# Performance work log

Measured on AMD Instinct MI355X. Metric: run time of the kernel, lower is better.

Reference implementation:

```python
"""One layer of a hybrid decoder trunk with sandwich RMSNorm.

Token-mixing sub-layer: parallel branches with learned gates (Griffin/Hawk style merge).
  h = RMSNorm_pre(x); one combined input projection h @ w_in whose columns are split into
  [RWKV-7 r,k,v + decay / in-context-rate / gate low-rank downs | S5 input u | two per-channel gates].
  Branch A: RWKV-7 time mixing (data-dependent decay, vector-valued delta-rule state).
  Branch B: S5 diagonal complex SSM over channel groups of 16, 64 complex states per group,
            ZOH discretisation, associative scan, Re(C s) + D u, then GELU + sigmoid GLU.
  Each branch -> D_MODEL via its own projection, merged as sigmoid(gA)*A + sigmoid(gB)*B,
  then one output projection; post-RMSNorm output added to the residual.
Channel sub-layer: gated MLP with a causal depthwise conv (width 3) between up-projection and
  activation; sandwich RMSNorm.
Input x: (BATCH, SEQ, D_MODEL) float32; output: (BATCH, SEQ, D_MODEL).
"""
import math
import jax, jax.numpy as jnp
from jax import lax

D_MODEL = 1024
BATCH = 8
SEQ = 4096
DEPTH = 1

RWKV_WIDTH = D_MODEL // 2
RWKV_HEAD = 64
RWKV_HEADS = RWKV_WIDTH // RWKV_HEAD
DECAY_RANK = 64
AAA_RANK = 64
GATE_RANK = 128
RWKV_SPLITS = (RWKV_WIDTH, 2 * RWKV_WIDTH, 3 * RWKV_WIDTH,
               3 * RWKV_WIDTH + DECAY_RANK, 3 * RWKV_WIDTH + DECAY_RANK + AAA_RANK)
N_RWKV_COLS = 3 * RWKV_WIDTH + DECAY_RANK + AAA_RANK + GATE_RANK
LNX_EPS = 64e-5
S5_WIDTH = D_MODEL // 2
S5_GROUP = 16
S5_GROUPS = S5_WIDTH // S5_GROUP
S5_STATE = 64
STEP_MIN = 1e-3
STEP_MAX = 1e-1
N_IN_COLS = N_RWKV_COLS + S5_WIDTH + 2 * D_MODEL
D_FF = 256 * ((8 * D_MODEL // 3 + 255) // 256)
CONV_WIDTH = 3
NORM_EPS = 1e-6


def rms_norm(x, g):
    xf = x.astype(jnp.float32)
    y = xf * lax.rsqrt(jnp.mean(xf * xf, axis=-1, keepdims=True) + NORM_EPS)
    return y.astype(x.dtype) * g


def token_shift(p, mu):
    prev = jnp.pad(p, ((0, 0), (1, 0), (0, 0)))[:, :-1]
    return p + (prev - p) * mu


def wkv7_scan(r, decay, k, v, a_vec, b_vec):
    bsz, _, nh, n = r.shape

    def step(S, inp):
        r_t, w_t, k_t, v_t, a_t, b_t = inp
        sa = jnp.einsum('bhij,bhj->bhi', S, a_t)
        S = (S * w_t[:, :, None, :] + sa[..., None] * b_t[:, :, None, :]
             + v_t[..., None] * k_t[:, :, None, :])
        return S, jnp.einsum('bhij,bhj->bhi', S, r_t)

    xs = tuple(jnp.moveaxis(t, 1, 0) for t in (r, decay, k, v, a_vec, b_vec))
    S0 = jnp.zeros((bsz, nh, n, n), jnp.float32)
    _, ys = lax.scan(step, S0, xs)
    return jnp.moveaxis(ys, 0, 1)


def rwkv7_branch(p, mu, w0, w2, a0, a2, g2, k_k, k_a, r_k, lnx_w, lnx_b):
    dtype = p.dtype
    f32 = jnp.float32
    bsz, L, _ = p.shape
    p = token_shift(p.astype(f32), mu.astype(f32))
    r, k, v, wd, ad, gd = jnp.split(p, RWKV_SPLITS, axis=-1)
    w = -jax.nn.softplus(-(w0 + jnp.tanh(wd) @ w2)) - 0.5
    decay = jnp.exp(-jnp.exp(w))
    a = jax.nn.sigmoid(a0 + ad @ a2)
    g = jax.nn.sigmoid(gd) @ g2
    hs = (bsz, L, RWKV_HEADS, RWKV_HEAD)
    kk = (k * k_k).reshape(hs)
    kk = kk / jnp.maximum(jnp.linalg.norm(kk, axis=-1, keepdims=True), 1e-12)
    k = k * (1.0 + (a - 1.0) * k_a)
    rh, kh, vh = r.reshape(hs), k.reshape(hs), v.reshape(hs)
    ah = a.reshape(hs)
    y = wkv7_scan(rh, decay.reshape(hs), kh, vh, -kk, kk * ah)
    mean = jnp.mean(y, axis=-1, keepdims=True)
    var = jnp.mean(jnp.square(y - mean), axis=-1, keepdims=True)
    y = ((y - mean) * lax.rsqrt(var + LNX_EPS)).reshape(bsz, L, RWKV_WIDTH) * lnx_w + lnx_b
    bonus = jnp.sum(rh * kh * r_k, axis=-1, keepdims=True) * vh
    y = (y + bonus.reshape(bsz, L, RWKV_WIDTH)) * g
    return y.astype(dtype)


def s5_combine(left, right):
    a_i, b_i = left
    a_j, b_j = right
    return a_j * a_i, a_j * b_i + b_j


def s5_branch(u, a_re, a_im, b_re, b_im, c_re, c_im, d, log_step, w_glu, b_glu):
    f32 = jnp.float32
    bsz, L, _ = u.shape
    lam = lax.complex(a_re.astype(f32), a_im.astype(f32))
    dt = jnp.exp(log_step.astype(f32))[:, None]
    a_bar = jnp.exp(lam * dt)
    b_bar = ((a_bar - 1.0) / lam)[..., None] * lax.complex(b_re.astype(f32), b_im.astype(f32))
    c = lax.complex(c_re.astype(f32), c_im.astype(f32))
    ug = u.astype(f32).reshape(bsz, L, S5_GROUPS, S5_GROUP)
    bu = jnp.einsum('gpc,blgc->blgp', b_bar, ug.astype(jnp.complex64))
    a_elems = jnp.broadcast_to(a_bar, (1, L, S5_GROUPS, S5_STATE))
    _, states = lax.associative_scan(s5_combine, (a_elems, bu), axis=1)
    y = jnp.real(jnp.einsum('gcp,blgp->blgc', c, states)) + d.astype(f32).reshape(S5_GROUPS, S5_GROUP) * ug
    y = jax.nn.gelu(y.reshape(bsz, L, S5_WIDTH)).astype(u.dtype)
    return y * jax.nn.sigmoid(y @ w_glu + b_glu)


def conv_ffn(h, w_up, conv_w, conv_b, w_down):
    L = h.shape[1]
    z = h @ w_up
    zp = jnp.pad(z, ((0, 0), (CONV_WIDTH - 1, 0), (0, 0)))
    z = conv_b + sum(conv_w[j] * zp[:, j:j + L] for j in range(CONV_WIDTH))
    gate, val = jnp.split(z, 2, axis=-1)
    return (jax.nn.gelu(gate) * val) @ w_down


def setup_inputs(seed: int = 0) -> dict:
    key = jax.random.key(seed)
    ks = jax.random.split(key, 40)
    f32 = jnp.float32
    Ld, W, G, P, C, F = DEPTH, RWKV_WIDTH, S5_GROUPS, S5_STATE, S5_GROUP, D_FF

    def nrm(k, shape, scale):
        return jax.random.normal(k, shape, f32) * scale

    def gain(k, shape):
        return 1.0 + 0.05 * jax.random.normal(k, shape, f32)

    n = jnp.arange(P, dtype=f32)
    return {
        'x': nrm(ks[0], (BATCH, SEQ, D_MODEL), 1.0),
        'norm_mix_pre': gain(ks[1], (Ld, D_MODEL)),
        'norm_mix_post': gain(ks[2], (Ld, D_MODEL)),
        'norm_ffn_pre': gain(ks[3], (Ld, D_MODEL)),
        'norm_ffn_post': gain(ks[4], (Ld, D_MODEL)),
        'w_in': nrm(ks[5], (Ld, D_MODEL, N_IN_COLS), D_MODEL ** -0.5),
        'b_gate': nrm(ks[6], (Ld, 2 * D_MODEL), 0.02),
        'rwkv_shift_mu': jax.random.uniform(ks[7], (Ld, N_RWKV_COLS), f32, 0.0, 1.0),
        'rwkv_w0': jax.random.uniform(ks[8], (Ld, W), f32, -6.0, -1.0),
        'rwkv_w2': nrm(ks[9], (Ld, DECAY_RANK, W), 0.1 * DECAY_RANK ** -0.5),
        'rwkv_a0': nrm(ks[10], (Ld, W), 0.1),
        'rwkv_a2': nrm(ks[11], (Ld, AAA_RANK, W), 0.1 * AAA_RANK ** -0.5),
        'rwkv_g2': nrm(ks[12], (Ld, GATE_RANK, W), GATE_RANK ** -0.5),
        'rwkv_k_k': 0.85 + 0.05 * jax.random.normal(ks[13], (Ld, W), f32),
        'rwkv_k_a': gain(ks[14], (Ld, W)),
        'rwkv_r_k': nrm(ks[15], (Ld, RWKV_HEADS, RWKV_HEAD), 0.3),
        'rwkv_lnx_w': gain(ks[16], (Ld, W)),
        'rwkv_lnx_b': nrm(ks[17], (Ld, W), 0.02),
        's5_a_re': -0.5 + 0.01 * jax.random.normal(ks[18], (Ld, G, P), f32),
        's5_a_im': math.pi * n + 0.01 * jax.random.normal(ks[19], (Ld, G, P), f32),
        's5_b_re': nrm(ks[20], (Ld, G, P, C), (2 * C) ** -0.5),
        's5_b_im': nrm(ks[21], (Ld, G, P, C), (2 * C) ** -0.5),
        's5_c_re': nrm(ks[22], (Ld, G, C, P), P ** -0.5),
        's5_c_im': nrm(ks[23], (Ld, G, C, P), P ** -0.5),
        's5_d': nrm(ks[24], (Ld, S5_WIDTH), 1.0),
        's5_log_step': jax.random.uniform(ks[25], (Ld, G), f32, math.log(STEP_MIN), math.log(STEP_MAX)),
        's5_w_glu': nrm(ks[26], (Ld, S5_WIDTH, S5_WIDTH), S5_WIDTH ** -0.5),
        's5_b_glu': nrm(ks[27], (Ld, S5_WIDTH), 0.02),
        'w_branch_rwkv': nrm(ks[28], (Ld, W, D_MODEL), W ** -0.5),
        'w_branch_s5': nrm(ks[29], (Ld, S5_WIDTH, D_MODEL), S5_WIDTH ** -0.5),
        'w_out': nrm(ks[30], (Ld, D_MODEL, D_MODEL), D_MODEL ** -0.5),
        'ffn_w_up': nrm(ks[31], (Ld, D_MODEL, 2 * F), D_MODEL ** -0.5),
        'ffn_conv_w': nrm(ks[32], (Ld, CONV_WIDTH, 2 * F), CONV_WIDTH ** -0.5),
        'ffn_conv_b': nrm(ks[33], (Ld, 2 * F), 0.02),
        'ffn_w_down': nrm(ks[34], (Ld, F, D_MODEL), F ** -0.5),
    }


def reference(x, norm_mix_pre, norm_mix_post, norm_ffn_pre, norm_ffn_post, w_in, b_gate,
              rwkv_shift_mu, rwkv_w0, rwkv_w2, rwkv_a0, rwkv_a2, rwkv_g2, rwkv_k_k, rwkv_k_a,
              rwkv_r_k, rwkv_lnx_w, rwkv_lnx_b, s5_a_re, s5_a_im, s5_b_re, s5_b_im, s5_c_re,
              s5_c_im, s5_d, s5_log_step, s5_w_glu, s5_b_glu, w_branch_rwkv, w_branch_s5, w_out,
              ffn_w_up, ffn_conv_w, ffn_conv_b, ffn_w_down):
    for l in range(DEPTH):
        h = rms_norm(x, norm_mix_pre[l])
        proj = h @ w_in[l]
        p_rwkv = proj[..., :N_RWKV_COLS]
        u_s5 = proj[..., N_RWKV_COLS:N_RWKV_COLS + S5_WIDTH]
        gates = jax.nn.sigmoid(proj[..., N_RWKV_COLS + S5_WIDTH:] + b_gate[l])
        g_rwkv, g_s5 = jnp.split(gates, 2, axis=-1)
        o_rwkv = rwkv7_branch(p_rwkv, rwkv_shift_mu[l], rwkv_w0[l], rwkv_w2[l], rwkv_a0[l],
                              rwkv_a2[l], rwkv_g2[l], rwkv_k_k[l], rwkv_k_a[l], rwkv_r_k[l],
                              rwkv_lnx_w[l], rwkv_lnx_b[l]) @ w_branch_rwkv[l]
        o_s5 = s5_branch(u_s5, s5_a_re[l], s5_a_im[l], s5_b_re[l], s5_b_im[l], s5_c_re[l],
                         s5_c_im[l], s5_d[l], s5_log_step[l], s5_w_glu[l], s5_b_glu[l]) @ w_branch_s5[l]
        mixed = (g_rwkv * o_rwkv + g_s5 * o_s5) @ w_out[l]
        x = x + rms_norm(mixed, norm_mix_post[l])
        h = rms_norm(x, norm_ffn_pre[l])
        f = conv_ffn(h, ffn_w_up[l], ffn_conv_w[l], ffn_conv_b[l], ffn_w_down[l])
        x = x + rms_norm(f, norm_ffn_post[l])
    return x
```

## Files before the change

### kernel.hip

```cpp
#include <hip/hip_runtime.h>
#include <cstdio>
#include <cstdint>

#define LAS __attribute__((address_space(3)))
#define GAS __attribute__((address_space(1)))
typedef unsigned short bf16_t;
typedef short bf16x8 __attribute__((ext_vector_type(8)));
typedef float f32x4 __attribute__((ext_vector_type(4)));
typedef float f32x2 __attribute__((ext_vector_type(2)));
typedef unsigned u32x4 __attribute__((ext_vector_type(4)));
typedef unsigned u32x2 __attribute__((ext_vector_type(2)));
typedef GAS unsigned gu32;

constexpr int T = 32768, SEQ = 4096, NB = 8, D = 1024, NIN = 4352, NRW = 1792, RW = 512, FF = 2816, FH = 1408;
constexpr int NHEAD = 8, HD = 64, NCH = 64  , NUNIT = NB * NHEAD * NCH;
constexpr int S5G = 32, S5ROWS = T / 16, UGLD = 384;

constexpr size_t MiB = 1u << 20;
constexpr size_t WS_CTL = 0, CTL_ZERO_BYTES = 1 * MiB;
constexpr size_t WS_WIN = 1 * MiB;
constexpr size_t WS_WUP = WS_WIN + (size_t)NIN * D * 2;
constexpr size_t WS_WDN = WS_WUP + (size_t)2 * FF * D * 2;
constexpr size_t WS_WOUT = WS_WDN + (size_t)D * FF * 2;
constexpr size_t WS_WBRS = WS_WOUT + (size_t)D * D * 2;
constexpr size_t WS_WGLU = WS_WBRS + (size_t)D * D * 2;
constexpr size_t WS_W2T = WS_WGLU + (size_t)RW * RW * 2;
constexpr size_t WS_A2T = WS_W2T + (size_t)RW * 64 * 2;
constexpr size_t WS_G2T = WS_A2T + (size_t)RW * 64 * 2;
constexpr size_t WS_B1A = WS_G2T + (size_t)RW * 128 * 2;
constexpr size_t WS_B1B = WS_B1A + (size_t)S5G * 256 * 256 * 2;
constexpr size_t WS_AL = WS_B1B + (size_t)S5G * 256 * 384 * 2;
constexpr size_t WS_WEND = WS_AL + (size_t)S5G * 64 * 2 * 4;
static_assert(WS_WEND <= 44 * MiB, "weights region");
constexpr size_t WS_XN = 44 * MiB;
constexpr size_t WS_QRT = 44 * MiB, WS_WYT = 76 * MiB;
constexpr size_t WS_MERGED = 44 * MiB, WS_H2 = 44 * MiB, WS_F = 44 * MiB;
constexpr size_t WS_PR = 108 * MiB;
constexpr size_t WS_MIXED = 304 * MiB, WS_STAT1 = 368 * MiB;
constexpr size_t WS_ACT = 108 * MiB;
constexpr size_t WS_STAT2 = 284 * MiB;
constexpr size_t WS_UG = 220 * MiB;
constexpr size_t WS_GATES = 268 * MiB;
constexpr size_t WS_SLOC = 396 * MiB, WS_YSP = 396 * MiB;
constexpr size_t WS_GBUF = 428 * MiB;
constexpr size_t WS_BONUS = 460 * MiB;
constexpr size_t WS_VT = 461 * MiB;
constexpr size_t WS_LRSCR = 493 * MiB;
constexpr size_t WS_Z = 336 * MiB;
constexpr size_t WS_END = 512 * MiB;
constexpr size_t DO_H = 0, DO_GT = 36 * MiB, DO_SST = 96 * MiB, DO_YRS = 0;
constexpr int GLD = 72;

constexpr int CW_BAR = 4096, CW_HF = 32768, CW_XNQ = 64;
constexpr size_t WS_HZ = 290 * MiB, HZ_BYTES = (size_t)2816 * 4 * 2 * 32 * 8;

constexpr int RING_BYTES = 131072, LDSCTL_OFF = RING_BYTES, MISC_OFF = LDSCTL_OFF + 320, XTRA_OFF = LDSCTL_OFF + 1024, LDS_BYTES = 155648;
constexpr int NWAVES = 8;

#define RLX_AGENT __ATOMIC_RELAXED, __HIP_MEMORY_SCOPE_AGENT
#define LDS_WAIT() asm volatile("s_waitcnt lgkmcnt(0)" ::: "memory")
#define VM_WAIT() asm volatile("s_waitcnt vmcnt(0)" ::: "memory")

typedef __bf16 bf16x2_t __attribute__((ext_vector_type(2)));
__device__ __forceinline__ unsigned cvt_pk_bf16(float lo, float hi) { const f32x2 v = {lo, hi}; return __builtin_bit_cast(unsigned, __builtin_convertvector(v, bf16x2_t)); }
__device__ __forceinline__ float bf_lo(unsigned w) { return __uint_as_float(w << 16); }
__device__ __forceinline__ float bf_hi(unsigned w) { return __uint_as_float(w & 0xffff0000u); }
__device__ __forceinline__ float bf1(bf16_t h) { return __uint_as_float((unsigned)h << 16); }
__device__ __forceinline__ float fexp(float x) { return __builtin_amdgcn_exp2f(x * 1.44269504089f); }
__device__ __forceinline__ float fsigmoid(float x) { return __builtin_amdgcn_rcpf(1.0f + __builtin_amdgcn_exp2f(-1.44269504089f * x)); }
__device__ __forceinline__ float ftanh(float x) { return 1.0f - 2.0f * __builtin_amdgcn_rcpf(1.0f + __builtin_amdgcn_exp2f(2.88539008178f * x)); }
__device__ __forceinline__ float fgelu(float x) { const float u = 0.7978845608f * (x + 0.044715f * x * x * x); return x * fsigmoid(2.0f * u); }
__device__ __forceinline__ void unpack8(u32x4 w, float (&f)[8]) { f[0] = bf_lo(w.x); f[1] = bf_hi(w.x); f[2] = bf_lo(w.y); f[3] = bf_hi(w.y); f[4] = bf_lo(w.z); f[5] = bf_hi(w.z); f[6] = bf_lo(w.w); f[7] = bf_hi(w.w); }
__device__ __forceinline__ u32x4 pack8(const float (&f)[8]) { u32x4 w; w.x = cvt_pk_bf16(f[0], f[1]); w.y = cvt_pk_bf16(f[2], f[3]); w.z = cvt_pk_bf16(f[4], f[5]); w.w = cvt_pk_bf16(f[6], f[7]); return w; }
__device__ __forceinline__ float wave_sum(float v) {
#pragma unroll
    for (int o = 1; o < 64; o <<= 1) v += __shfl_xor(v, o);
    return v;
}

#define XB_TMO      128
#define XB_XCNT(j)  (256  + 64 * (j))
#define XB_XSUB(j)  (1280 + 64 * (j))
#define XB_XGEN(j)  (2304 + 64 * (j))
#define XB_TOP      3328
#define XB_TOPGEN   3392
#define XCD_BAR_WORDS 3456
#define XB_SPIN_CAP (1u << 18)
__device__ __forceinline__ unsigned xb_ld(unsigned* p)              { return __hip_atomic_load(p, __ATOMIC_RELAXED, __HIP_MEMORY_SCOPE_AGENT); }
__device__ __forceinline__ unsigned xb_add(unsigned* p, unsigned v) { return __hip_atomic_fetch_add(p, v, __ATOMIC_RELAXED, __HIP_MEMORY_SCOPE_AGENT); }
__device__ __forceinline__ unsigned xb_xcc_id() { return (unsigned)__builtin_amdgcn_s_getreg((3 << 11) | 20) & 0xFu; }
#define XB_SPIN(cond, bar) do { unsigned _sp = 0; while (cond) { __builtin_amdgcn_s_sleep(1); \
    if ((++_sp & 255u) == 0u) { if (xb_ld(&(bar)[XB_TMO])) break; if (_sp > XB_SPIN_CAP) { atomicAdd(&(bar)[XB_TMO], 1u); break; } } } } while (0)
struct XcdBarrier { unsigned* bar; unsigned x; volatile LAS unsigned* st; };
__device__ __forceinline__ XcdBarrier xcd_barrier_post(unsigned* bar, volatile LAS unsigned* st) {
    XcdBarrier b; b.bar = bar; b.x = xb_xcc_id(); b.st = st;
    if (threadIdx.x == 0) (void)xb_add(&bar[XB_XCNT(b.x)], 1u);
    return b;
}
__device__ __forceinline__ void xcd_barrier_complete(unsigned* bar, unsigned x, unsigned& nloc, unsigned& nx) {
    const unsigned G = gridDim.x * gridDim.y * gridDim.z;
    unsigned sum, cnt, mine, sp = 0u;
    for (;;) {
        sum = 0u; cnt = 0u; mine = 0u;
#pragma unroll
        for (unsigned j = 0; j < 16; ++j) { const unsigned c = xb_ld(&bar[XB_XCNT(j)]); sum += c; cnt += (c > 0u) ? 1u : 0u; mine = (j == x) ? c : mine; }
        if (sum == G) break;
        __builtin_amdgcn_s_sleep(1);
        if ((++sp & 255u) == 0u) { if (xb_ld(&bar[XB_TMO])) break; if (sp > XB_SPIN_CAP) { atomicAdd(&bar[XB_TMO], 1u); break; } }
    }
    nloc = mine > 0u ? mine : 1u; nx = cnt > 0u ? cnt : 1u;
}
__device__ __forceinline__ void xcd_barrier(const XcdBarrier& b) {
    asm volatile("s_waitcnt vmcnt(0)" ::: "memory");
    __syncthreads();
    if (threadIdx.x == 0) {
        unsigned* bar = b.bar;
        __builtin_amdgcn_s_waitcnt(0);
        unsigned nloc = b.st[0], nx = b.st[1];
        if (nloc == 0u) { xcd_barrier_complete(bar, b.x, nloc, nx); b.st[0] = nloc; b.st[1] = nx; }
        const unsigned old = xb_add(&bar[XB_XSUB(b.x)], 1u);
        const unsigned gen = old / nloc;
        if (old + 1u == (gen + 1u) * nloc) {
            __builtin_amdgcn_fence(__ATOMIC_RELEASE, "agent");
            asm volatile("s_waitcnt vmcnt(0)" ::: "memory");
            const unsigned og = xb_add(&bar[XB_TOP], 1u);
            const unsigned tg = og / nx;
            if (og + 1u == (tg + 1u) * nx) xb_add(&bar[XB_TOPGEN], 1u);
            else XB_SPIN(xb_ld(&bar[XB_TOPGEN]) == tg, bar);
            __builtin_amdgcn_fence(__ATOMIC_ACQUIRE, "agent");
            xb_add(&bar[XB_XGEN(b.x)], 1u);
            asm volatile("s_waitcnt vmcnt(0)" ::: "memory");
        } else {
            XB_SPIN(xb_ld(&bar[XB_XGEN(b.x)]) == gen, bar);
            __builtin_amdgcn_fence(__ATOMIC_ACQUIRE, "agent");
            asm volatile("s_waitcnt vmcnt(0)" ::: "memory");
        }
    }
    __syncthreads();
}

namespace pg8 {
constexpr int BM = 256, BK = 64, HALF = 128, HTB = HALF * BK * 2, STAGE_BYTES = 8 * HTB, NXCD = 8, WGM = 8;
__host__ __device__ __forceinline__ int lds_byte(int r, int c) { const int st = (r >> 4) * 2 + (c >> 5), rr = r & 15, cc = c & 31, ob = rr * 64 + cc * 2; return st * 1024 + (ob ^ (((ob >> 9) & 1) << 5)); }
__host__ __device__ __forceinline__ void stage_rc(int b, int& R, int& C) { const int st = b / 1024, sb = b % 1024, swz = sb ^ (((sb >> 9) & 1) << 5); R = (st >> 1) * 16 + swz / 64; C = (st & 1) * 32 + (swz % 64) / 2; }
__host__ __device__ __forceinline__ int perm32(int rho) { const int n = rho >> 4, i = rho & 15; return 8 * (i >> 2) + 4 * n + (i & 3); }

struct Unit { const char* a; const char* b; int pm, pn; };
struct Gemm { int K, lda, ldb, amode; };

struct StaticOrder {
    const bf16_t* A; const bf16_t* Bt; int lda, ldb;
    int nM, nN, nwg, G, c; size_t tstepA;
    __device__ void init(const bf16_t* A_, const bf16_t* Bt_, int lda_, int ldb_, int M, int N, int G_, int c_) { A = A_; Bt = Bt_; lda = lda_; ldb = ldb_; nM = M / BM; nN = N / BM; nwg = nM * nN; G = G_; c = c_; tstepA = (size_t)BM * lda * 2; }
    __device__ bool next(int i, Unit& u) const {
        const long L = (long)i * G + c; if (L >= nwg) return false;
        int wgid = (int)L; { const int q = nwg / NXCD, r = nwg % NXCD, xcd = wgid % NXCD, off = wgid / NXCD; wgid = (xcd < r ? xcd * (q + 1) : r * (q + 1) + (xcd - r) * q) + off; }
        const int nig = WGM * nN, gid = wgid / nig, fm = gid * WGM, gsz = (nM - fm) < WGM ? (nM - fm) : WGM;
        u.pm = fm + ((wgid % nig) % gsz); u.pn = (wgid % nig) / gsz;
        u.a = (const char*)A + (size_t)u.pm * tstepA; u.b = (const char*)Bt + (size_t)u.pn * BM * ldb * 2; return true;
    }
};

template <class Epi, class Sched, bool ALIGN_EPI = false, bool SP2 = true>
__device__ __forceinline__ void gemm_phase(LAS unsigned char* lds, const Gemm g, const Sched& S, const Epi& E, const int tid) {
    const int wid = __builtin_amdgcn_readfirstlane(tid >> 6), lane = tid & 63, wr = wid >> 2, wc = wid & 3, fr = lane & 15, fq = lane >> 4;
    const int K = g.K, nt = K / BK;
    unsigned voffA[2], voffB[2];
#pragma unroll
    for (int i = 0; i < 2; ++i) { int R, C; stage_rc(tid * 16 + i * 8192, R, C); const int Rb = Epi::PERM ? ((R & ~31) + perm32(R & 31)) : R;
        voffA[i] = g.amode ? (unsigned)((((C >> 4) * S5ROWS + (R >> 4)) * 256 + (R & 15) * 16 + (C & 15)) * 2) : (unsigned)(R * g.lda + C) * 2u; voffB[i] = (unsigned)(Rb * g.ldb + C) * 2u; }
    const size_t kstepB = (size_t)(BK * 2), kstepA = g.amode ? (size_t)4 * S5ROWS * 256 * 2 : (size_t)(BK * 2);
    const size_t hstepA = g.amode ? (size_t)8 * 256 * 2 : (size_t)HALF * g.lda * 2, hstepB = (size_t)HALF * g.ldb * 2;
    const unsigned ldsw = (unsigned)wid * 1024u;
    const int aoff = lds_byte(wr * 64 + fr, fq * 8), boff = lds_byte(wc * 32 + fr, fq * 8);
#define PG8_SA(b, h) (((b) * 2 + (h)) * HTB)
#define PG8_SB(b, h) ((4 + (b) * 2 + (h)) * HTB)
#define PG8_STAGE(bufoff, gbase, voff) do { _Pragma("unroll") for (int _i = 0; _i < 2; ++_i) \
        __builtin_amdgcn_global_load_lds((const unsigned*)((const char*)(gbase) + (voff)[_i]), (LAS unsigned*)(lds + (bufoff) + ldsw + _i * 8192), 16, 0, 0); } while (0)
#define PG8_LDA(dst, b, h) do { _Pragma("unroll") for (int m = 0; m < 4; ++m) _Pragma("unroll") for (int k = 0; k < 2; ++k) dst[m][k] = *(const LAS bf16x8*)(lds + PG8_SA(b, h) + aoff + m * 2048 + k * 1024); } while (0)
#define PG8_LDB(dst, b, h) do { _Pragma("unroll") for (int n = 0; n < 2; ++n) _Pragma("unroll") for (int k = 0; k < 2; ++k) dst[n][k] = *(const LAS bf16x8*)(lds + PG8_SB(b, h) + boff + n * 2048 + k * 1024); } while (0)
#define PG8_MMA(ai, bj, At, Bt) do { __builtin_amdgcn_s_setprio(1); _Pragma("unroll") for (int m = 0; m < 4; ++m) _Pragma("unroll") for (int n = 0; n < 2; ++n) _Pragma("unroll") for (int k = 0; k < 2; ++k) \
        acc[ai][bj][m][n] = __builtin_amdgcn_mfma_f32_16x16x32_bf16(Bt[n][k], At[m][k], acc[ai][bj][m][n], 0, 0, 0); __builtin_amdgcn_s_setprio(0); } while (0)
#define PG8_WAIT_V(n) asm volatile("s_waitcnt vmcnt(" #n ")" ::: "memory")
#define PG8_WAIT_L(n) asm volatile("s_waitcnt lgkmcnt(" #n ")" ::: "memory")
#define PG8_BAR __builtin_amdgcn_s_barrier()
#define PG8_SCHED __builtin_amdgcn_sched_barrier(0)
    Unit cur, nxt; int ui = 0;
    if (!S.next(0, cur)) return;
    f32x4 acc[2][2][4][2];
#pragma unroll
    for (int a = 0; a < 2; ++a)
#pragma unroll
        for (int b = 0; b < 2; ++b)
#pragma unroll
            for (int m = 0; m < 4; ++m)
#pragma unroll
                for (int n = 0; n < 2; ++n) acc[a][b][m][n] = (f32x4){0.f, 0.f, 0.f, 0.f};
    bf16x8 At[4][2], B0[2][2], B1[2][2];
    const char* cA = cur.a; const char* cB = cur.b;
    static_assert(SP2, "only the SP2 loop is kept");
    PG8_STAGE(PG8_SB(0, 0), cB, voffB); PG8_STAGE(PG8_SB(0, 1), cB + hstepB, voffB); PG8_STAGE(PG8_SA(0, 0), cA, voffA); PG8_STAGE(PG8_SA(0, 1), cA + hstepA, voffA);
    if (wr == 1) PG8_BAR;
    PG8_WAIT_V(2); PG8_BAR;
    PG8_STAGE(PG8_SB(1, 0), cB + kstepB, voffB); PG8_STAGE(PG8_SA(1, 0), cA + kstepA, voffA); PG8_STAGE(PG8_SB(1, 1), cB + hstepB + kstepB, voffB);
    PG8_WAIT_V(6); PG8_BAR;
    for (;;) {
        const bool has_next = S.next(ui + 1, nxt);
        const char* nA = has_next ? nxt.a : cA; const char* nB = has_next ? nxt.b : cB;
#pragma unroll 1
        for (int t = 0; t < nt; t += 2) {
            if constexpr (Epi::HAS_MID) { if (t == E.mid_t) { E.mid(acc, cur, wr, wc, fr, fq); PG8_SCHED; } }
            const bool last = (t == nt - 2);
            const char* a1 = cA + (size_t)(t + 1) * kstepA;
            const char* a2 = last ? nA : cA + (size_t)(t + 2) * kstepA; const char* b2 = last ? nB : cB + (size_t)(t + 2) * kstepB;
            const char* a3 = a2 + kstepA; const char* b3 = b2 + kstepB;
            PG8_LDB(B0, 0, 0); PG8_LDB(B1, 0, 1); PG8_SCHED; PG8_LDA(At, 0, 0); PG8_STAGE(PG8_SA(1, 1), a1 + hstepA, voffA);
            PG8_WAIT_V(8); PG8_WAIT_L(0); PG8_BAR; PG8_MMA(0, 0, At, B0); PG8_MMA(0, 1, At, B1); PG8_BAR; PG8_SCHED;
            PG8_LDA(At, 0, 1); PG8_STAGE(PG8_SB(0, 0), b2, voffB); PG8_STAGE(PG8_SB(0, 1), b2 + hstepB, voffB); PG8_STAGE(PG8_SA(0, 0), a2, voffA);
            PG8_WAIT_V(8); PG8_WAIT_L(0); PG8_BAR; PG8_MMA(1, 0, At, B0); PG8_MMA(1, 1, At, B1); PG8_BAR; PG8_SCHED;
            PG8_LDB(B0, 1, 0); PG8_LDB(B1, 1, 1); PG8_SCHED; PG8_LDA(At, 1, 0); PG8_STAGE(PG8_SA(0, 1), a2 + hstepA, voffA);
            PG8_WAIT_V(8); PG8_WAIT_L(0); PG8_BAR; PG8_MMA(0, 0, At, B0); PG8_MMA(0, 1, At, B1); PG8_BAR; PG8_SCHED;
            PG8_LDA(At, 1, 1); PG8_STAGE(PG8_SB(1, 0), b3, voffB); PG8_STAGE(PG8_SB(1, 1), b3 + hstepB, voffB); PG8_STAGE(PG8_SA(1, 0), a3, voffA);
            PG8_WAIT_V(8); PG8_WAIT_L(0); PG8_BAR; PG8_MMA(1, 0, At, B0); PG8_MMA(1, 1, At, B1); PG8_BAR; PG8_SCHED;
        }
        if constexpr (ALIGN_EPI) { if (wr == 0) PG8_BAR; }
        E(acc, cur, wr, wc, fr, fq);
        if (!has_next) break;
#pragma unroll
        for (int a = 0; a < 2; ++a)
#pragma unroll
            for (int b = 0; b < 2; ++b)
#pragma unroll
                for (int m = 0; m < 4; ++m)
#pragma unroll
                    for (int n = 0; n < 2; ++n) acc[a][b][m][n] = (f32x4){0.f, 0.f, 0.f, 0.f};
        cur = nxt; cA = nA; cB = nB; ++ui;
        if constexpr (ALIGN_EPI) { if (wr == 1) PG8_BAR; }
    }
    PG8_WAIT_V(0);
    if constexpr (!ALIGN_EPI) { if (wr == 0) PG8_BAR; }
    PG8_BAR;
#undef PG8_SA
#undef PG8_SB
#undef PG8_STAGE
#undef PG8_LDA
#undef PG8_LDB
#undef PG8_MMA
#undef PG8_WAIT_V
#undef PG8_WAIT_L
#undef PG8_BAR
#undef PG8_SCHED
}

template <class F> struct EpiGen8 {
    static constexpr bool PERM = true, HAS_MID = false; F f; int mid_t;
    __device__ __forceinline__ void mid(f32x4 (&)[2][2][4][2], const Unit&, int, int, int, int) const {}
    __device__ __forceinline__ void operator()(const f32x4 (&acc)[2][2][4][2], const Unit& u, int wr, int wc, int fr, int fq) const {
#pragma unroll
        for (int ai = 0; ai < 2; ++ai)
#pragma unroll
            for (int m = 0; m < 4; ++m) { const int r = ai * HALF + wr * 64 + m * 16 + fr;
#pragma unroll
                for (int bj = 0; bj < 2; ++bj) f(u, r, bj * HALF + wc * 32 + 8 * fq, acc[ai][bj][m][0], acc[ai][bj][m][1]);
                if constexpr (F::PIN) __builtin_amdgcn_sched_barrier(0); }
    }
};
}

typedef const float* cfp_t;
typedef __attribute__((address_space(4))) const cfp_t* InTab;
struct Frame {
    LAS unsigned char* lds;
    volatile LAS unsigned* MISC;
    gu32* ctl;
    int tid, lane, wave, vcu, G;
    unsigned char* ws; unsigned char* dout; unsigned char* ws0; unsigned char* dout0;
    InTab in;
};
enum { I_X = 0, I_NMPRE, I_NMPOST, I_NFPRE, I_NFPOST, I_WIN, I_BGATE, I_MU, I_W0, I_W2, I_A0, I_A2, I_G2, I_KK, I_KA, I_RK, I_LNW, I_LNB,
       I_SARE, I_SAIM, I_SBRE, I_SBIM, I_SCRE, I_SCIM, I_SD, I_SLOG, I_WGLU, I_BGLU, I_WBR, I_WBS, I_WOUT, I_WUP, I_CONVW, I_CONVB, I_WDN };

__device__ __forceinline__ void p0_transpose_item(const float* W, int ldw, int k0, int src0, bf16_t* WT, int ldt, int drow0, int koff, const float* kscale, LAS float* scr, int lane) {
    const int q = lane & 7, rb = lane >> 3;
    f32x4 v[8]; float sc[8];
#pragma unroll
    for (int i = 0; i < 8; ++i) { const int kk = 8 * i + rb; v[i] = __builtin_nontemporal_load((const f32x4*)(W + (size_t)(k0 + kk) * ldw + src0 + 4 * q)); sc[i] = kscale ? kscale[k0 + kk] : 1.0f; }
#pragma unroll
    for (int i = 0; i < 8; ++i) { const int kk = 8 * i + rb; LAS float* d = scr + kk * 33 + 4 * q; d[0] = v[i].x * sc[i]; d[1] = v[i].y * sc[i]; d[2] = v[i].z * sc[i]; d[3] = v[i].w * sc[i]; }
    LDS_WAIT(); asm volatile("" ::: "memory");
    const int c = lane & 7;
#pragma unroll
    for (int j = 0; j < 4; ++j) { const int n = (lane >> 3) + 8 * j; const LAS float* s = scr + (8 * c) * 33 + n;
        u32x4 o; o.x = cvt_pk_bf16(s[0 * 33], s[1 * 33]); o.y = cvt_pk_bf16(s[2 * 33], s[3 * 33]); o.z = cvt_pk_bf16(s[4 * 33], s[5 * 33]); o.w = cvt_pk_bf16(s[6 * 33], s[7 * 33]);
        *(GAS u32x4*)(WT + (size_t)(drow0 + n) * ldt + koff + k0 + 8 * c) = o; }
    LDS_WAIT(); asm volatile("" ::: "memory");
}
struct TrMat { int in_idx, K, N, ldt, koff, kind; size_t dst; int scale_idx; };
__device__ __forceinline__ void p0_do_matrix(Frame& F, const TrMat& mtx, int r, LAS float* scr) {
    const int nblk = mtx.N / 32, kb = r / nblk, nb = r % nblk;
    int src0 = 32 * nb;
    if (mtx.kind == 1) {
        const int pn = (32 * nb) >> 8, within = (32 * nb) & 255;
        src0 = (within < 128 ? 0 : FF - 128) + 128 * pn + within;
    }
    p0_transpose_item(F.in[mtx.in_idx], mtx.N, 64 * kb, src0, (bf16_t*)(F.ws + mtx.dst), mtx.ldt, 32 * nb, mtx.koff, mtx.scale_idx >= 0 ? F.in[mtx.scale_idx] : nullptr, scr, F.lane);
}
__device__ __forceinline__ void p0_s5_group(Frame& F, int g) {
    LAS float* pwr = (LAS float*)(F.lds);
    LAS float* pwi = pwr + 17 * 64;
    LAS float* bbr = pwi + 17 * 64;
    LAS float* bbi = bbr + 1024;
    LAS float* cre = bbi + 1024;
    LAS float* cim = cre + 1024;
    LAS float* kk = cim + 1024;
    const float dt = expf(F.in[I_SLOG][g]);
    for (int idx = F.tid; idx < 17 * 64; idx += 512) { const int k = idx >> 6, p = idx & 63;
        const float are = F.in[I_SARE][g * 64 + p], aim = F.in[I_SAIM][g * 64 + p];
        const float mag = expf((float)k * are * dt); float sn, cs; sincosf((float)k * aim * dt, &sn, &cs);
        pwr[idx] = mag * cs; pwi[idx] = mag * sn; }
    for (int idx = F.tid; idx < 1024; idx += 512) { cre[idx] = F.in[I_SCRE][g * 1024 + idx]; cim[idx] = F.in[I_SCIM][g * 1024 + idx]; }
    __syncthreads();
    for (int idx = F.tid; idx < 1024; idx += 512) { const int p = idx >> 4;
        const float are = F.in[I_SARE][g * 64 + p], aim = F.in[I_SAIM][g * 64 + p];
        const float nr = pwr[64 + p] - 1.0f, ni = pwi[64 + p];
        const float den = 1.0f / (are * are + aim * aim);
        const float qr = (nr * are + ni * aim) * den, qi = (ni * are - nr * aim) * den;
        const float br = F.in[I_SBRE][g * 1024 + idx], bi = F.in[I_SBIM][g * 1024 + idx];
        bbr[idx] = qr * br - qi * bi; bbi[idx] = qr * bi + qi * br; }
    __syncthreads();
    {
        const int kc = F.tid & 255, ph = F.tid >> 8, k = kc >> 4, c = kc & 15; float s[16];
#pragma unroll
        for (int e = 0; e < 16; ++e) s[e] = 0.f;
        for (int p = 32 * ph; p < 32 * ph + 32; ++p) { const float cr_ = cre[c * 64 + p], ci_ = cim[c * 64 + p], pr_ = pwr[k * 64 + p], pi_ = pwi[k * 64 + p];
            const float xr = cr_ * pr_ - ci_ * pi_, xi = cr_ * pi_ + ci_ * pr_;
#pragma unroll
            for (int e4 = 0; e4 < 4; ++e4) { const f32x4 br = *(LAS const f32x4*)(bbr + p * 16 + 4 * e4), bi = *(LAS const f32x4*)(bbi + p * 16 + 4 * e4);
#pragma unroll
                for (int e = 0; e < 4; ++e) s[4 * e4 + e] += xr * br[e] - xi * bi[e]; } }
        LAS float* part = kk + 4096;
        if (ph == 1) {
#pragma unroll
            for (int e4 = 0; e4 < 4; ++e4) *(LAS f32x4*)(part + kc * 16 + 4 * e4) = (f32x4){s[4 * e4], s[4 * e4 + 1], s[4 * e4 + 2], s[4 * e4 + 3]}; }
        __syncthreads();
        if (ph == 0) {
#pragma unroll
            for (int e4 = 0; e4 < 4; ++e4) { const f32x4 o = *(LAS const f32x4*)(part + kc * 16 + 4 * e4);
#pragma unroll
                for (int e = 0; e < 4; ++e) { float v = s[4 * e4 + e] + o[e]; if (k == 0 && c == 4 * e4 + e) v += F.in[I_SD][g * 16 + c]; kk[kc * 16 + 4 * e4 + e] = v; } } }
    }
    __syncthreads();
    bf16_t* B1b = (bf16_t*)(F.ws + WS_B1B) + (size_t)g * 256 * 384;
    for (int idx = F.tid; idx < 256 * 48; idx += 512) { const int n = idx / 48, j = idx - n * 48, t = n >> 4, c = n & 15; float v[8];
        if (j < 32) { const int tau = j >> 1, cp0 = (j & 1) * 8; const int ko = (t >= tau ? t - tau : 0) * 256 + c * 16 + cp0; const float m = (t >= tau) ? 1.f : 0.f;
            const f32x4 a0 = *(LAS const f32x4*)(kk + ko), a1 = *(LAS const f32x4*)(kk + ko + 4);
#pragma unroll
            for (int e = 0; e < 4; ++e) { v[e] = a0[e] * m; v[4 + e] = a1[e] * m; } }
        else { const int p0 = (j - 32) * 4; const f32x4 cr4 = *(LAS const f32x4*)(cre + c * 64 + p0), ci4 = *(LAS const f32x4*)(cim + c * 64 + p0), pr4 = *(LAS const f32x4*)(pwr + (t + 1) * 64 + p0), pi4 = *(LAS const f32x4*)(pwi + (t + 1) * 64 + p0);
#pragma unroll
            for (int q = 0; q < 4; ++q) { v[2 * q] = cr4[q] * pr4[q] - ci4[q] * pi4[q]; v[2 * q + 1] = -(cr4[q] * pi4[q] + ci4[q] * pr4[q]); } }
        *(u32x4*)(B1b + (size_t)n * 384 + 8 * j) = pack8(v); }
    bf16_t* B1a = (bf16_t*)(F.ws + WS_B1A) + (size_t)g * 256 * 256;
    for (int idx = F.tid; idx < 256 * 32; idx += 512) { const int n = idx >> 5, j = idx & 31; float v[8];
#pragma unroll
        for (int e = 0; e < 8; ++e) v[e] = 0.f;
        if (n < 128) { const int p = n >> 1, tau = j >> 1, cp0 = (j & 1) * 8; const float pr_ = pwr[(15 - tau) * 64 + p], pi_ = pwi[(15 - tau) * 64 + p];
            const f32x4 r0 = *(LAS const f32x4*)(bbr + p * 16 + cp0), r1 = *(LAS const f32x4*)(bbr + p * 16 + cp0 + 4), i0 = *(LAS const f32x4*)(bbi + p * 16 + cp0), i1 = *(LAS const f32x4*)(bbi + p * 16 + cp0 + 4);
#pragma unroll
            for (int e = 0; e < 8; ++e) { const float br = e < 4 ? r0[e & 3] : r1[e & 3], bi = e < 4 ? i0[e & 3] : i1[e & 3]; v[e] = (n & 1) ? (pr_ * bi + pi_ * br) : (pr_ * br - pi_ * bi); } }
        *(u32x4*)(B1a + (size_t)n * 256 + 8 * j) = pack8(v); }
    float* aL = (float*)(F.ws + WS_AL) + g * 128;
    if (F.tid < 64) { aL[2 * F.tid] = pwr[16 * 64 + F.tid]; aL[2 * F.tid + 1] = pwi[16 * 64 + F.tid]; }
    __syncthreads();
}
#define DO_MAT(in_idx, K_, N_, ldt_, koff_, kind_, dst_, sc_) do { const TrMat mtx{in_idx, K_, N_, ldt_, koff_, kind_, dst_, sc_}; const int items = ((K_) / 64) * ((N_) / 32); \
        for (int it = gw; it < base + items; it += NGW) { if (it >= base) p0_do_matrix(F, mtx, it - base, scr); } base += items; } while (0)
__device__ __forceinline__ void p0_late_mats(Frame& F, int gw, int NGW) {
    LAS float* scr = (LAS float*)(F.lds + F.wave * 16384);
    int base = 0;
    DO_MAT(I_WUP, D, 2 * FF, D, 0, 1, WS_WUP, I_NFPRE); DO_MAT(I_WDN, FF, D, FF, 0, 0, WS_WDN, -1); DO_MAT(I_WOUT, D, D, D, 0, 0, WS_WOUT, -1);
    DO_MAT(I_WBR, RW, D, D, 0, 0, WS_WBRS, -1); DO_MAT(I_WBS, RW, D, D, RW, 0, WS_WBRS, -1); DO_MAT(I_WGLU, RW, RW, RW, 0, 0, WS_WGLU, -1);
}
__device__ __forceinline__ void p0_prologue(Frame& F) {
    const bool s5wg = F.vcu < S5G && F.G > S5G;
    if (F.vcu < S5G) p0_s5_group(F, F.vcu);
    if (!s5wg) {
        LAS float* scr = (LAS float*)(F.lds + F.wave * 16384);
        const int gw = (F.G > S5G ? F.vcu - S5G : F.vcu) * NWAVES + F.wave, NGW = (F.G > S5G ? F.G - S5G : F.G) * NWAVES;
        int base = 0;
        DO_MAT(I_WIN, D, NIN, D, 0, 0, WS_WIN, I_NMPRE);
        DO_MAT(I_W2, 64, RW, 64, 0, 0, WS_W2T, -1); DO_MAT(I_A2, 64, RW, 64, 0, 0, WS_A2T, -1); DO_MAT(I_G2, 128, RW, 128, 0, 0, WS_G2T, -1);
    }
    {
        bf16_t* XN = (bf16_t*)(F.ws + WS_XN);
        const int nch = T / 4, split = (F.G > S5G) ? nch / 2 : 0;
#pragma unroll 1
        for (int pass = 0; pass < 2; ++pass) {
            if (pass == 0 && (s5wg || split == 0)) continue;
            const int lo = pass == 0 ? 0 : split, hi = pass == 0 ? split : nch;
            const int gw = (pass == 0 ? F.vcu - S5G : F.vcu) * NWAVES + F.wave, NGW = (pass == 0 ? F.G - S5G : F.G) * NWAVES;
#pragma unroll 1
            for (int ch = lo + gw; ch < hi; ch += NGW) {
                const int m = 4 * ch;
                f32x4 v[4][4]; float s[4];
#pragma unroll
                for (int q = 0; q < 4; ++q) { const GAS f32x4* xr = (const GAS f32x4*)(F.in[I_X] + (size_t)(m + q) * D) + F.lane;
#pragma unroll
                    for (int j = 0; j < 4; ++j) v[q][j] = __builtin_nontemporal_load((const f32x4*)(xr + 64 * j)); }
#pragma unroll
                for (int q = 0; q < 4; ++q) { s[q] = 0.f;
#pragma unroll
                    for (int j = 0; j < 4; ++j) s[q] += (v[q][j].x * v[q][j].x + v[q][j].y * v[q][j].y) + (v[q][j].z * v[q][j].z + v[q][j].w * v[q][j].w); }
#pragma unroll
                for (int q = 0; q < 4; ++q) { const float r = 1.0f / sqrtf(wave_sum(s[q]) * (1.f / D) + 1e-6f);
                    GAS u32x2* o = (GAS u32x2*)(XN + (size_t)(m + q) * D) + F.lane;
#pragma unroll
                    for (int j = 0; j < 4; ++j) { u32x2 w; w.x = cvt_pk_bf16(v[q][j].x * r, v[q][j].y * r); w.y = cvt_pk_bf16(v[q][j].z * r, v[q][j].w * r); o[64 * j] = w; } }
            }
        }
    }
}

struct EpiInProj {
    static constexpr bool PERM = true, HAS_MID = false;
    bf16_t* PR; bf16_t* UG; bf16_t* GT; const float* bg; int mid_t;
    __device__ __forceinline__ void mid(f32x4 (&)[2][2][4][2], const pg8::Unit&, int, int, int, int) const {}
    __device__ __forceinline__ void operator()(const f32x4 (&acc)[2][2][4][2], const pg8::Unit& u, int wr, int wc, int fr, int fq) const {
        f32x4 b0[2], b1[2];
        if (u.pn >= 9) {
#pragma unroll
            for (int bj = 0; bj < 2; ++bj) { const int gc = (u.pn - 9) * 256 + bj * 128 + wc * 32 + 8 * fq; b0[bj] = *(const f32x4*)(bg + gc); b1[bj] = *(const f32x4*)(bg + gc + 4); } }
#pragma unroll
        for (int ai = 0; ai < 2; ++ai)
#pragma unroll
            for (int m = 0; m < 4; ++m) { const int row = u.pm * 256 + ai * 128 + wr * 64 + m * 16 + fr;
#pragma unroll
                for (int bj = 0; bj < 2; ++bj) { const int cl = bj * 128 + wc * 32 + 8 * fq; const f32x4 v0 = acc[ai][bj][m][0], v1 = acc[ai][bj][m][1]; u32x4 w;
                    if (u.pn < 7) { w.x = cvt_pk_bf16(v0[0], v0[1]); w.y = cvt_pk_bf16(v0[2], v0[3]); w.z = cvt_pk_bf16(v1[0], v1[1]); w.w = cvt_pk_bf16(v1[2], v1[3]);
                        *(u32x4*)(PR + (size_t)row * NRW + u.pn * 256 + cl) = w; }
                    else if (u.pn < 9) { const int cr = (u.pn - 7) * 256 + cl, g = cr >> 4, c0 = cr & 15;
                        w.x = cvt_pk_bf16(v0[0], v0[1]); w.y = cvt_pk_bf16(v0[2], v0[3]); w.z = cvt_pk_bf16(v1[0], v1[1]); w.w = cvt_pk_bf16(v1[2], v1[3]);
                        *(u32x4*)(UG + ((size_t)g * S5ROWS + (row >> 4)) * UGLD + (row & 15) * 16 + c0) = w; }
                    else { const int gc = (u.pn - 9) * 256 + cl;
                        w.x = cvt_pk_bf16(fsigmoid(v0[0] + b0[bj][0]), fsigmoid(v0[1] + b0[bj][1])); w.y = cvt_pk_bf16(fsigmoid(v0[2] + b0[bj][2]), fsigmoid(v0[3] + b0[bj][3]));
                        w.z = cvt_pk_bf16(fsigmoid(v1[0] + b1[bj][0]), fsigmoid(v1[1] + b1[bj][1])); w.w = cvt_pk_bf16(fsigmoid(v1[2] + b1[bj][2]), fsigmoid(v1[3] + b1[bj][3]));
                        __builtin_nontemporal_store(w, (u32x4*)(GT + ((size_t)(u.pm * 8 + (u.pn - 9)) << 16) + (((wr * 4 + wc) * 16 + (ai * 4 + m) * 2 + bj) << 9) + (fq * 16 + fr) * 8)); } }
                __builtin_amdgcn_sched_barrier(0); }
    }
};
struct FS5Out {
    static constexpr bool PIN = true;
    bf16_t* YSP;
    __device__ __forceinline__ void operator()(const pg8::Unit& u, int r, int cl, f32x4 v0, f32x4 v1) const {
        const int crow = u.pm * 256 + r; u32x4 w;
        w.x = cvt_pk_bf16(fgelu(v0[0]), fgelu(v0[1])); w.y = cvt_pk_bf16(fgelu(v0[2]), fgelu(v0[3])); w.z = cvt_pk_bf16(fgelu(v1[0]), fgelu(v1[1])); w.w = cvt_pk_bf16(fgelu(v1[2]), fgelu(v1[3]));
        *(u32x4*)(YSP + ((size_t)u.pn * S5ROWS + crow) * 256 + cl) = w;
    }
};
struct EpiGlu {
    static constexpr bool PERM = true, HAS_MID = false;
    const bf16_t* YSP; bf16_t* YS; const float* bglu; int mid_t;
    __device__ __forceinline__ void mid(f32x4 (&)[2][2][4][2], const pg8::Unit&, int, int, int, int) const {}
    __device__ __forceinline__ void operator()(const f32x4 (&acc)[2][2][4][2], const pg8::Unit& u, int wr, int wc, int fr, int fq) const {
        u32x4 yv[2][4][2]; f32x4 b0[2], b1[2];
#pragma unroll
        for (int bj = 0; bj < 2; ++bj) { const int col = u.pn * 256 + bj * 128 + wc * 32 + 8 * fq; b0[bj] = *(const f32x4*)(bglu + col); b1[bj] = *(const f32x4*)(bglu + col + 4); }
#pragma unroll
        for (int ai = 0; ai < 2; ++ai)
#pragma unroll
            for (int m = 0; m < 4; ++m)
#pragma unroll
                for (int bj = 0; bj < 2; ++bj) { const int row = u.pm * 256 + ai * 128 + wr * 64 + m * 16 + fr, col = u.pn * 256 + bj * 128 + wc * 32 + 8 * fq;
                    yv[ai][m][bj] = __builtin_nontemporal_load((const u32x4*)(YSP + ((size_t)(col >> 4) * S5ROWS + (row >> 4)) * 256 + (row & 15) * 16 + (col & 15))); }
#pragma unroll
        for (int ai = 0; ai < 2; ++ai)
#pragma unroll
            for (int m = 0; m < 4; ++m) {
#pragma unroll
                for (int bj = 0; bj < 2; ++bj) { const int row = u.pm * 256 + ai * 128 + wr * 64 + m * 16 + fr, col = u.pn * 256 + bj * 128 + wc * 32 + 8 * fq; float y[8]; unpack8(yv[ai][m][bj], y);
                    const f32x4 v0 = acc[ai][bj][m][0], v1 = acc[ai][bj][m][1]; u32x4 w;
                    w.x = cvt_pk_bf16(y[0] * fsigmoid(v0[0] + b0[bj][0]), y[1] * fsigmoid(v0[1] + b0[bj][1])); w.y = cvt_pk_bf16(y[2] * fsigmoid(v0[2] + b0[bj][2]), y[3] * fsigmoid(v0[3] + b0[bj][3]));
                    w.z = cvt_pk_bf16(y[4] * fsigmoid(v1[0] + b1[bj][0]), y[5] * fsigmoid(v1[1] + b1[bj][1])); w.w = cvt_pk_bf16(y[6] * fsigmoid(v1[2] + b1[bj][2]), y[7] * fsigmoid(v1[3] + b1[bj][3]));
                    *(u32x4*)(YS + (size_t)row * D + RW + col) = w; }
                __builtin_amdgcn_sched_barrier(0); }
    }
};
struct FStore {
    static constexpr bool PIN = false;
    bf16_t* O; int ldc;
    __device__ __forceinline__ void operator()(const pg8::Unit& u, int r, int cl, f32x4 v0, f32x4 v1) const {
        u32x4 w; w.x = cvt_pk_bf16(v0[0], v0[1]); w.y = cvt_pk_bf16(v0[2], v0[3]); w.z = cvt_pk_bf16(v1[0], v1[1]); w.w = cvt_pk_bf16(v1[2], v1[3]);
        *(u32x4*)(O + (size_t)(u.pm * 256 + r) * ldc + u.pn * 256 + cl) = w;
    }
};
struct EpiMerge {
    static constexpr bool PERM = true, HAS_MID = true;
    const bf16_t* GT; bf16_t* O; int mid_t;
    __device__ __forceinline__ void mid(f32x4 (&acc)[2][2][4][2], const pg8::Unit& u, int wr, int wc, int fr, int fq) const {
        unsigned vo = (unsigned)((((wr * 4 + wc) * 16) << 9) + (fq * 16 + fr) * 8) * 2u; asm volatile("" : "+v"(vo));
        const char* gr = (const char*)(GT + ((size_t)(u.pm * 8 + u.pn) << 16)); const char* gs = (const char*)(GT + ((size_t)(u.pm * 8 + 4 + u.pn) << 16));
#pragma unroll
        for (int ai = 0; ai < 2; ++ai)
#pragma unroll
            for (int m = 0; m < 4; ++m) {
                u32x4 a[2], b[2];
#pragma unroll
                for (int bj = 0; bj < 2; ++bj) { const unsigned go = vo + (unsigned)((((ai * 4 + m) * 2 + bj) << 9) * 2); a[bj] = __builtin_nontemporal_load((const u32x4*)(gr + go)); b[bj] = __builtin_nontemporal_load((const u32x4*)(gs + go)); }
                __builtin_amdgcn_sched_barrier(0);
#pragma unroll
                for (int bj = 0; bj < 2; ++bj) {
                    const unsigned aw[4] = {a[bj].x, a[bj].y, a[bj].z, a[bj].w}, bw[4] = {b[bj].x, b[bj].y, b[bj].z, b[bj].w};
#pragma unroll
                    for (int h = 0; h < 4; ++h) {
                        acc[ai][bj][m][h >> 1][2 * (h & 1)] *= bf_lo(aw[h]) * __builtin_amdgcn_rcpf(bf_lo(bw[h]));
                        acc[ai][bj][m][h >> 1][2 * (h & 1) + 1] *= bf_hi(aw[h]) * __builtin_amdgcn_rcpf(bf_hi(bw[h])); } }
                __builtin_amdgcn_sched_barrier(0);
            }
    }
    __device__ __forceinline__ void operator()(const f32x4 (&acc)[2][2][4][2], const pg8::Unit& u, int wr, int wc, int fr, int fq) const {
        const size_t lo = ((size_t)((wr * 4 + wc) * 16) << 9) + (fq * 16 + fr) * 8;
        const bf16_t* gs = GT + ((size_t)(u.pm * 8 + 4 + u.pn) << 16) + lo;
        u32x4 gv[2][4][2];
#pragma unroll
        for (int ai = 0; ai < 2; ++ai)
#pragma unroll
            for (int m = 0; m < 4; ++m)
#pragma unroll
                for (int bj = 0; bj < 2; ++bj) gv[ai][m][bj] = __builtin_nontemporal_load((const u32x4*)(gs + (((ai * 4 + m) * 2 + bj) << 9)));
#pragma unroll
        for (int ai = 0; ai < 2; ++ai)
#pragma unroll
            for (int m = 0; m < 4; ++m) {
#pragma unroll
                for (int bj = 0; bj < 2; ++bj) { const int row = u.pm * 256 + ai * 128 + wr * 64 + m * 16 + fr, col = u.pn * 256 + bj * 128 + wc * 32 + 8 * fq; float g[8]; unpack8(gv[ai][m][bj], g);
                    const f32x4 v0 = acc[ai][bj][m][0], v1 = acc[ai][bj][m][1]; u32x4 w;
                    w.x = cvt_pk_bf16(v0[0] * g[0], v0[1] * g[1]); w.y = cvt_pk_bf16(v0[2] * g[2], v0[3] * g[3]); w.z = cvt_pk_bf16(v1[0] * g[4], v1[1] * g[5]); w.w = cvt_pk_bf16(v1[2] * g[6], v1[3] * g[7]);
                    *(u32x4*)(O + (size_t)row * D + col) = w; }
                __builtin_amdgcn_sched_barrier(0); }
    }
};
struct UpOrder {
    const bf16_t* H2; const bf16_t* Wt; int G, c;
    __device__ bool next(int i, pg8::Unit& u) const {
        constexpr int nM = NB * 16, nN = 22, nwg = nM * nN;
        const long L = (long)i * G + c; if (L >= nwg) return false;
        int wgid = (int)L; { const int q = nwg / 8, r = nwg % 8, xcd = wgid % 8, off = wgid / 8; wgid = (xcd < r ? xcd * (q + 1) : r * (q + 1) + (xcd - r) * q) + off; }
        const int nig = 8 * nN, gid = wgid / nig, fm = gid * 8, gsz = (nM - fm) < 8 ? (nM - fm) : 8;
        u.pm = fm + ((wgid % nig) % gsz); u.pn = (wgid % nig) / gsz;
        u.a = (const char*)H2 + ((size_t)u.pm * 256 * D) * 2; u.b = (const char*)(Wt + (size_t)u.pn * 256 * D); return true;
    }
};
template <int CTRL> __device__ __forceinline__ unsigned dppu(unsigned v) { return (unsigned)__builtin_amdgcn_update_dpp(0, (int)v, CTRL, 0xf, 0xf, true); }
template <int CTRL> __device__ __forceinline__ unsigned dppk(unsigned keep, unsigned v) { return (unsigned)__builtin_amdgcn_update_dpp((int)keep, (int)v, CTRL, 0xf, 0xf, false); }
struct EpiConvAct {
    static constexpr bool PERM = true, HAS_MID = false;
    bf16_t* ACT; const float* cw; const float* cb; LAS unsigned* EX; unsigned long long* HZ; unsigned* tmo; int mid_t;
    __device__ __forceinline__ void mid(f32x4 (&)[2][2][4][2], const pg8::Unit&, int, int, int, int) const {}
    __device__ __forceinline__ void operator()(f32x4 (&acc)[2][2][4][2], const pg8::Unit& u, int wr, int wc, int fr, int fq) const {
        const int b = u.pm >> 4, k = u.pm & 15, t0 = 256 * k;
        u32x2 zp[2][2][4][2];
#pragma unroll
        for (int ai = 0; ai < 2; ++ai)
#pragma unroll
            for (int bj = 0; bj < 2; ++bj)
#pragma unroll
                for (int m = 0; m < 4; ++m)
#pragma unroll
                    for (int n = 0; n < 2; ++n) { const f32x4 v = acc[ai][bj][m][n]; u32x2 w; w.x = cvt_pk_bf16(v[0], v[1]); w.y = cvt_pk_bf16(v[2], v[3]); zp[ai][bj][m][n] = w; }
        if (fr >= 14) {
#pragma unroll
            for (int ai = 0; ai < 2; ++ai)
#pragma unroll
                for (int bj = 0; bj < 2; ++bj)
#pragma unroll
                    for (int n = 0; n < 2; ++n) *(LAS u32x2*)(EX + (((wc * 4 + 2 * ai + wr) * 2 + (fr - 14)) * 32 + bj * 16 + fq * 4 + n * 2)) = zp[ai][bj][3][n]; }
        if (wr == 1 && k < 15 && fr >= 14) {
            unsigned long long* hz = HZ + ((size_t)(u.pm * 22 + u.pn) * 8 + wc * 2 + (fr - 14)) * 32;
#pragma unroll
            for (int bj = 0; bj < 2; ++bj)
#pragma unroll
                for (int n = 0; n < 2; ++n) { __hip_atomic_store(hz + bj * 16 + fq * 4 + n * 2, (1ull << 32) | zp[1][bj][3][n].x, RLX_AGENT); __hip_atomic_store(hz + bj * 16 + fq * 4 + n * 2 + 1, (1ull << 32) | zp[1][bj][3][n].y, RLX_AGENT); }
        }
        asm volatile("s_waitcnt lgkmcnt(0)" ::: "memory"); __builtin_amdgcn_s_barrier(); asm volatile("" ::: "memory");
        const int ch0 = u.pn * 128 + wc * 32 + 8 * fq;
        f32x4 wg[2][3], wv[2][3], bg[2], bv[2];
#pragma unroll
        for (int n = 0; n < 2; ++n) {
#pragma unroll
            for (int j = 0; j < 3; ++j) { wg[n][j] = *(const f32x4*)(cw + (size_t)j * 2 * FF + ch0 + 4 * n); wv[n][j] = *(const f32x4*)(cw + (size_t)j * 2 * FF + FF + ch0 + 4 * n); }
            bg[n] = *(const f32x4*)(cb + ch0 + 4 * n); bv[n] = *(const f32x4*)(cb + FF + ch0 + 4 * n); }
#pragma unroll
        for (int gi = 1; gi <= 8; ++gi) {
            const int ai = (gi & 7) >> 2, m = gi & 3, blk = 2 * ai + wr;
            u32x2 pp[2][2];
#pragma unroll
            for (int bj = 0; bj < 2; ++bj)
#pragma unroll
                for (int n = 0; n < 2; ++n) { pp[bj][n].x = 0u; pp[bj][n].y = 0u; }
            if (m > 0) {
#pragma unroll
                for (int bj = 0; bj < 2; ++bj)
#pragma unroll
                    for (int n = 0; n < 2; ++n) pp[bj][n] = zp[ai][bj][m - 1][n];
            } else if (blk > 0) {
                if (fr >= 14) {
#pragma unroll
                    for (int bj = 0; bj < 2; ++bj)
#pragma unroll
                        for (int n = 0; n < 2; ++n) pp[bj][n] = *(LAS const u32x2*)(EX + (((wc * 4 + blk - 1) * 2 + (fr - 14)) * 32 + bj * 16 + fq * 4 + n * 2)); }
            } else if (k > 0) {
                if (fr >= 14) {
                    const unsigned long long* hz = HZ + ((size_t)((u.pm - 1) * 22 + u.pn) * 8 + wc * 2 + (fr - 14)) * 32;
#pragma unroll
                    for (int bj = 0; bj < 2; ++bj)
#pragma unroll
                        for (int n = 0; n < 2; ++n) { unsigned long long x0, x1; unsigned sp_ = 0;
                            for (;;) { x0 = __hip_atomic_load(hz + bj * 16 + fq * 4 + n * 2, RLX_AGENT); x1 = __hip_atomic_load(hz + bj * 16 + fq * 4 + n * 2 + 1, RLX_AGENT);
                                if ((x0 >> 32) == 1ull && (x1 >> 32) == 1ull) break; __builtin_amdgcn_s_sleep(2); if (++sp_ > (1u << 20)) { __hip_atomic_store(tmo, 1u, RLX_AGENT); break; } }
                            pp[bj][n].x = (unsigned)x0; pp[bj][n].y = (unsigned)x1; } }
            }
            u32x2 outp[2];
#pragma unroll
            for (int n = 0; n < 2; ++n) {
                const u32x2 zg = zp[ai][0][m][n], zv = zp[ai][1][m][n], pg = pp[0][n], pv = pp[1][n];
                u32x2 g1, g2, v1, v2;
                g1.x = dppk<0x111>(dppu<0x10F>(pg.x), zg.x); g1.y = dppk<0x111>(dppu<0x10F>(pg.y), zg.y); g2.x = dppk<0x112>(dppu<0x10E>(pg.x), zg.x); g2.y = dppk<0x112>(dppu<0x10E>(pg.y), zg.y);
                v1.x = dppk<0x111>(dppu<0x10F>(pv.x), zv.x); v1.y = dppk<0x111>(dppu<0x10F>(pv.y), zv.y); v2.x = dppk<0x112>(dppu<0x10E>(pv.x), zv.x); v2.y = dppk<0x112>(dppu<0x10E>(pv.y), zv.y);
                f32x2 o2[2];
#pragma unroll
                for (int e = 0; e < 2; ++e) {
                    const unsigned w0g = e ? zg.y : zg.x, w1g = e ? g1.y : g1.x, w2g = e ? g2.y : g2.x, w0v = e ? zv.y : zv.x, w1v = e ? v1.y : v1.x, w2v = e ? v2.y : v2.x;
                    const f32x2 z0g = {bf_lo(w0g), bf_hi(w0g)}, z1g = {bf_lo(w1g), bf_hi(w1g)}, z2g = {bf_lo(w2g), bf_hi(w2g)}, z0v = {bf_lo(w0v), bf_hi(w0v)}, z1v = {bf_lo(w1v), bf_hi(w1v)}, z2v = {bf_lo(w2v), bf_hi(w2v)};
                    const f32x2 kg0 = {wg[n][0][2 * e], wg[n][0][2 * e + 1]}, kg1 = {wg[n][1][2 * e], wg[n][1][2 * e + 1]}, kg2 = {wg[n][2][2 * e], wg[n][2][2 * e + 1]}, kb = {bg[n][2 * e], bg[n][2 * e + 1]};
                    const f32x2 kv0 = {wv[n][0][2 * e], wv[n][0][2 * e + 1]}, kv1 = {wv[n][1][2 * e], wv[n][1][2 * e + 1]}, kv2 = {wv[n][2][2 * e], wv[n][2][2 * e + 1]}, kc = {bv[n][2 * e], bv[n][2 * e + 1]};
                    const f32x2 cg = kb + kg0 * z2g + kg1 * z1g + kg2 * z0g, cv = kc + kv0 * z2v + kv1 * z1v + kv2 * z0v;
                    const f32x2 t = cg * cg, q = t * (f32x2){-0.1029432f, -0.1029432f} + (f32x2){-2.3022082f, -2.3022082f}, pw = cg * q;
                    const f32x2 ex = {__builtin_amdgcn_exp2f(pw.x), __builtin_amdgcn_exp2f(pw.y)}, dn = ex + (f32x2){1.f, 1.f};
                    const f32x2 rc = {__builtin_amdgcn_rcpf(dn.x), __builtin_amdgcn_rcpf(dn.y)};
                    o2[e] = (cg * cv) * rc; }
                const float o[4] = {o2[0].x, o2[0].y, o2[1].x, o2[1].y};
                outp[n].x = cvt_pk_bf16(o[0], o[1]); outp[n].y = cvt_pk_bf16(o[2], o[3]);
            }
            const int r = 128 * ai + 64 * wr + 16 * m + fr;
            { u32x4 w4; w4.x = outp[0].x; w4.y = outp[0].y; w4.z = outp[1].x; w4.w = outp[1].y; *(u32x4*)(ACT + ((size_t)(b * SEQ + t0 + r)) * FF + ch0) = w4; }
            __builtin_amdgcn_sched_barrier(0);
        }
    }
};
struct EpiRowStat {
    static constexpr bool PERM = true, HAS_MID = false; bf16_t* O; float* STAT; int mid_t;
    __device__ __forceinline__ void mid(f32x4 (&)[2][2][4][2], const pg8::Unit&, int, int, int, int) const {}
    __device__ __forceinline__ void operator()(const f32x4 (&acc)[2][2][4][2], const pg8::Unit& u, int wr, int wc, int fr, int fq) const {
#pragma unroll
        for (int ai = 0; ai < 2; ++ai)
#pragma unroll
            for (int m = 0; m < 4; ++m) { const int row = u.pm * 256 + ai * 128 + wr * 64 + m * 16 + fr; float s = 0.f;
#pragma unroll
                for (int bj = 0; bj < 2; ++bj) { const int col = u.pn * 256 + bj * 128 + wc * 32 + 8 * fq; const f32x4 v0 = acc[ai][bj][m][0], v1 = acc[ai][bj][m][1]; u32x4 w;
                    s += (v0[0] * v0[0] + v0[1] * v0[1]) + (v0[2] * v0[2] + v0[3] * v0[3]) + (v1[0] * v1[0] + v1[1] * v1[1]) + (v1[2] * v1[2] + v1[3] * v1[3]);
                    w.x = cvt_pk_bf16(v0[0], v0[1]); w.y = cvt_pk_bf16(v0[2], v0[3]); w.z = cvt_pk_bf16(v1[0], v1[1]); w.w = cvt_pk_bf16(v1[2], v1[3]);
                    __builtin_nontemporal_store(w, (u32x4*)(O + (size_t)row * D + col)); }
                s += __shfl_xor(s, 16); s += __shfl_xor(s, 32);
                if (fq == 0) STAT[(size_t)row * 16 + u.pn * 4 + wc] = s; }
    }
};
struct EpiSloc {
    static constexpr bool PERM = false, HAS_MID = false; float* SL; int mid_t;
    __device__ __forceinline__ void mid(f32x4 (&)[2][2][4][2], const pg8::Unit&, int, int, int, int) const {}
    __device__ __forceinline__ void operator()(const f32x4 (&acc)[2][2][4][2], const pg8::Unit& u, int wr, int wc, int fr, int fq) const {
#pragma unroll
        for (int ai = 0; ai < 2; ++ai)
#pragma unroll
            for (int m = 0; m < 4; ++m) { const int row = u.pm * 256 + ai * 128 + wr * 64 + m * 16 + fr; float* p = SL + ((size_t)u.pn * S5ROWS + row) * 128 + wc * 32 + 4 * fq;
                *(f32x4*)(p) = acc[ai][0][m][0]; *(f32x4*)(p + 16) = acc[ai][0][m][1]; }
    }
};
struct EpiSlocLds {
    static constexpr bool PERM = false, HAS_MID = false; LAS float* SL; int mid_t;
    __device__ __forceinline__ void mid(f32x4 (&)[2][2][4][2], const pg8::Unit&, int, int, int, int) const {}
    __device__ __forceinline__ void operator()(const f32x4 (&acc)[2][2][4][2], const pg8::Unit&, int wr, int wc, int fr, int fq) const {
        asm volatile("s_waitcnt vmcnt(0)" ::: "memory"); __builtin_amdgcn_s_barrier(); asm volatile("" ::: "memory");
#pragma unroll
        for (int ai = 0; ai < 2; ++ai)
#pragma unroll
            for (int m = 0; m < 4; ++m) { const int row = ai * 128 + wr * 64 + m * 16 + fr;
#pragma unroll
                for (int n = 0; n < 2; ++n) *(LAS f32x4*)(SL + row * 128 + (((wc * 8 + 4 * n + fq) ^ (row & 15)) << 2)) = acc[ai][0][m][n]; }
    }
};
struct S5One {
    const bf16_t* UG; const bf16_t* Bt; int ldb, gb;
    __device__ bool next(int i, pg8::Unit& u) const { if (i > 0) return false; const int g = gb >> 3; u.pm = gb & 7; u.pn = g;
        u.a = (const char*)(UG + ((size_t)g * S5ROWS + u.pm * 256) * UGLD); u.b = (const char*)(Bt + (size_t)g * 256 * ldb); return true; }
};
struct S5Order {
    const bf16_t* UG; const bf16_t* Bt; int ldb, G, c;
    __device__ bool next(int i, pg8::Unit& u) const { const int L = i * G + c; if (L >= S5G * 8) return false; const int g = L >> 3; u.pm = L & 7; u.pn = g;
        u.a = (const char*)(UG + ((size_t)g * S5ROWS + u.pm * 256) * UGLD); u.b = (const char*)(Bt + (size_t)g * 256 * ldb); return true; }
};

constexpr int LW = 72;
constexpr int SLOT = 64 * LW * 2;
#define SL(i) ((i) * SLOT)
#define BAR_LDS() do { asm volatile("s_waitcnt lgkmcnt(0)" ::: "memory"); __builtin_amdgcn_s_barrier(); asm volatile("" ::: "memory"); } while (0)
struct LdsMat { LAS const unsigned char* p; int ld; __device__ __forceinline__ bf16x8 frag(int row, int k) const { return *(LAS const bf16x8*)(p + ((size_t)row * ld + k) * 2); } };
struct GlbMat { const bf16_t* p; int ld; __device__ __forceinline__ bf16x8 frag(int row, int k) const { return *(const bf16x8*)(p + (size_t)row * ld + k); } };
template <int KD, class YM, class XM, class EPI>
__device__ __forceinline__ void mm64(const YM& Y, const XM& X, int wid, int lane, const EPI& epi) {
    asm volatile("" : "+v"(lane), "+s"(wid));
    const int at = wid >> 1, bt0 = (wid & 1) * 2, fr = lane & 15, fq = lane >> 4;
    f32x4 acc[2] = {(f32x4){0.f, 0.f, 0.f, 0.f}, (f32x4){0.f, 0.f, 0.f, 0.f}};
#pragma unroll
    for (int s = 0; s < KD / 32; ++s) {
        const bf16x8 yf = Y.frag(16 * at + fr, 32 * s + 8 * fq);
#pragma unroll
        for (int bi = 0; bi < 2; ++bi) { const bf16x8 xf = X.frag(16 * (bt0 + bi) + fr, 32 * s + 8 * fq);
            acc[bi] = __builtin_amdgcn_mfma_f32_16x16x32_bf16(xf, yf, acc[bi], 0, 0, 0); }
    }
#pragma unroll
    for (int bi = 0; bi < 2; ++bi) epi(16 * at + fr, 16 * (bt0 + bi) + 4 * fq, acc[bi]);
}
__device__ __forceinline__ void ld_yf(const LdsMat& Y, int at, int fr, int fq, bf16x8 (&y)[2]) {
#pragma unroll
    for (int s = 0; s < 2; ++s) y[s] = Y.frag(16 * at + fr, 32 * s + 8 * fq);
}
__device__ __forceinline__ void ld_xf(const LdsMat& X, int bt0, int fr, int fq, bf16x8 (&x)[2][2]) {
#pragma unroll
    for (int s = 0; s < 2; ++s)
#pragma unroll
        for (int bi = 0; bi < 2; ++bi) x[s][bi] = X.frag(16 * (bt0 + bi) + fr, 32 * s + 8 * fq);
}
__device__ __forceinline__ void mm_f(const bf16x8 (&y)[2], const bf16x8 (&x)[2][2], f32x4 (&acc)[2]) {
#pragma unroll
    for (int bi = 0; bi < 2; ++bi) acc[bi] = (f32x4){0.f, 0.f, 0.f, 0.f};
#pragma unroll
    for (int s = 0; s < 2; ++s)
#pragma unroll
        for (int bi = 0; bi < 2; ++bi) acc[bi] = __builtin_amdgcn_mfma_f32_16x16x32_bf16(x[s][bi], y[s], acc[bi], 0, 0, 0);
}
template <int KD>
__device__ __forceinline__ void preload_x(const GlbMat& X, int wid, int lane, bf16x8 (&xf)[KD / 32][2]) {
    const int bt0 = (wid & 1) * 2, fr = lane & 15, fq = lane >> 4;
#pragma unroll
    for (int s = 0; s < KD / 32; ++s)
#pragma unroll
        for (int bi = 0; bi < 2; ++bi) xf[s][bi] = X.frag(16 * (bt0 + bi) + fr, 32 * s + 8 * fq);
}
template <int KD, class YM, class EPI>
__device__ __forceinline__ void mm64_pre(const YM& Y, const bf16x8 (&xf)[KD / 32][2], int wid, int lane, const EPI& epi) {
    const int at = wid >> 1, bt0 = (wid & 1) * 2, fr = lane & 15, fq = lane >> 4;
    f32x4 acc[2] = {(f32x4){0.f, 0.f, 0.f, 0.f}, (f32x4){0.f, 0.f, 0.f, 0.f}};
#pragma unroll
    for (int s = 0; s < KD / 32; ++s) {
        const bf16x8 yf = Y.frag(16 * at + fr, 32 * s + 8 * fq);
#pragma unroll
        for (int bi = 0; bi < 2; ++bi) acc[bi] = __builtin_amdgcn_mfma_f32_16x16x32_bf16(xf[s][bi], yf, acc[bi], 0, 0, 0);
    }
#pragma unroll
    for (int bi = 0; bi < 2; ++bi) epi(16 * at + fr, 16 * (bt0 + bi) + 4 * fq, acc[bi]);
}
__device__ __forceinline__ void st_lds4(LAS unsigned char* base, int a, int b0, f32x4 v) { u32x2 w; w.x = cvt_pk_bf16(v[0], v[1]); w.y = cvt_pk_bf16(v[2], v[3]); *(LAS u32x2*)(base + ((size_t)a * LW + b0) * 2) = w; }
__device__ __forceinline__ f32x4 ld_lds4(LAS const unsigned char* base, int a, int b0) { const u32x2 w = *(LAS const u32x2*)(base + ((size_t)a * LW + b0) * 2); return (f32x4){bf_lo(w.x), bf_hi(w.x), bf_lo(w.y), bf_hi(w.y)}; }
__device__ __forceinline__ void st_glb4p(bf16_t* base, int a, int b0, f32x4 v) { u32x2 w; w.x = cvt_pk_bf16(v[0], v[1]); w.y = cvt_pk_bf16(v[2], v[3]); __builtin_nontemporal_store(w, (u32x2*)(base + (size_t)a * GLD + b0)); }
__device__ __forceinline__ void st_glb4(bf16_t* base, int a, int b0, f32x4 v) { u32x2 w; w.x = cvt_pk_bf16(v[0], v[1]); w.y = cvt_pk_bf16(v[2], v[3]); __builtin_nontemporal_store(w, (u32x2*)(base + (size_t)a * 64 + b0)); }

struct PrePf { u32x4 qa[3], qp[3], ra[4], rp[4], wt[4]; };
template <int PART>
__device__ __forceinline__ void rwkv_pre_fetch(Frame& F, int unit, bool lr_first, PrePf& P, int tid) {
    const int bh = unit >> 6, c = unit & 63, b = bh >> 3, h = bh & 7;
    const int t = tid >> 3, jb = tid & 7, j0 = jb * 8;
    const int tg = b * SEQ + c * 64 + t;
    const bool hasprev = (c * 64 + t) > 0;
    const bf16_t* prow = (const bf16_t*)(F.ws + WS_PR) + (size_t)tg * NRW; const bf16_t* pprv = hasprev ? prow - NRW : prow;
    if constexpr (PART != 1) {
#pragma unroll
        for (int seg = 0; seg < 3; ++seg) { const int col = seg * 512 + h * 64 + j0; P.qa[seg] = *(const u32x4*)(prow + col); P.qp[seg] = *(const u32x4*)(pprv + col); }
    }
    if constexpr (PART == 0) return;
    const u32x4* scr = (const u32x4*)(F.ws + WS_LRSCR) + ((size_t)F.vcu * 512 + tid) * 4;
    const u32x4* pa = lr_first ? (const u32x4*)(prow + 1536 + jb * 32) : scr; const u32x4* pp = lr_first ? (const u32x4*)(pprv + 1536 + jb * 32) : scr;
#pragma unroll
    for (int q4 = 0; q4 < 4; ++q4) { P.ra[q4] = pa[q4]; P.rp[q4] = pp[q4]; }
    P.wt[0] = ((const u32x4*)(F.ws + WS_W2T) + (size_t)h * 512)[tid]; P.wt[1] = ((const u32x4*)(F.ws + WS_A2T) + (size_t)h * 512)[tid];
    P.wt[2] = ((const u32x4*)(F.ws + WS_G2T) + (size_t)h * 1024)[tid]; P.wt[3] = ((const u32x4*)(F.ws + WS_G2T) + (size_t)h * 1024)[512 + tid];
}
__device__ __forceinline__ void rwkv_pre_put_w(LAS unsigned char* L, const PrePf& P, int tid) {
    const int r8 = tid >> 3, c8 = tid & 7, r16 = tid >> 4, c16 = tid & 15;
    *(LAS u32x4*)(L + SL(10) + ((size_t)r8 * LW + c8 * 8) * 2) = P.wt[0]; *(LAS u32x4*)(L + SL(11) + ((size_t)r8 * LW + c8 * 8) * 2) = P.wt[1];
    *(LAS u32x4*)(L + SL(12) + ((size_t)r16 * 136 + c16 * 8) * 2) = P.wt[2]; *(LAS u32x4*)(L + SL(12) + ((size_t)(32 + r16) * 136 + c16 * 8) * 2) = P.wt[3];
}
__device__ __forceinline__ void rwkv_pre_unit(Frame& F, int unit, int next_unit, bool lr_first, bool next_first, PrePf& P) {
    LAS unsigned char* L = F.lds;
    LAS float* XT = (LAS float*)(F.lds + XTRA_OFF);
    int tid = F.tid; asm volatile("" : "+v"(tid));
    int wid = F.wave; asm volatile("" : "+s"(wid));
    const int lane = tid & 63;
    const int bh = unit >> 6, c = unit & 63, b = bh >> 3, h = bh & 7;
    const int t = tid >> 3, jb = tid & 7, j0 = jb * 8;
    const int tg = b * SEQ + c * 64 + t;
    const bool hasprev = (c * 64 + t) > 0;
    const bf16_t* PR = (const bf16_t*)(F.ws + WS_PR);
    const bf16_t* prow = PR + (size_t)tg * NRW; const bf16_t* pprev = prow - NRW;
    LAS const float* mu = (LAS const float*)(F.lds + XTRA_OFF + 4096);
    LAS const float* par = mu + NRW;
    float rs[8], ks[8], vs[8];
    {
        const int c0 = 1536 + jb * 32;
        const float pmask = hasprev ? 1.f : 0.f;
        f32x4 mq[3][2];
#pragma unroll
        for (int seg = 0; seg < 3; ++seg) { const int col = seg * 512 + h * 64 + j0; mq[seg][0] = *(LAS const f32x4*)(mu + col); mq[seg][1] = *(LAS const f32x4*)(mu + col + 4); }
        LAS unsigned char* dst = (jb < 2) ? (L + SL(0) + ((size_t)t * LW + jb * 32) * 2) : (jb < 4) ? (L + SL(1) + ((size_t)t * LW + (jb - 2) * 32) * 2) : (L + SL(2) + ((size_t)t * 136 + (jb - 4) * 32) * 2);
        u32x4* scr = (u32x4*)(F.ws + WS_LRSCR) + ((size_t)F.vcu * 512 + tid) * 4;
        if (lr_first) {
            f32x4 ma[4][2];
#pragma unroll
            for (int q4 = 0; q4 < 4; ++q4) { ma[q4][0] = *(LAS const f32x4*)(mu + c0 + q4 * 8); ma[q4][1] = *(LAS const f32x4*)(mu + c0 + q4 * 8 + 4); }
#pragma unroll
            for (int q4 = 0; q4 < 4; ++q4) { float x[8], xp[8], o[8]; unpack8(P.ra[q4], x); unpack8(P.rp[q4], xp);
#pragma unroll
                for (int e = 0; e < 8; ++e) { const float mm = e < 4 ? ma[q4][0][e] : ma[q4][1][e - 4]; const float s = x[e] + (xp[e] * pmask - x[e]) * mm;
                    const float ex = __builtin_amdgcn_exp2f((jb < 2 ? 2.88539008178f : -1.44269504089f) * s), rc = __builtin_amdgcn_rcpf(1.0f + ex);
                    o[e] = jb < 2 ? 1.0f - 2.0f * rc : (jb < 4 ? s : rc); }
                const u32x4 w = pack8(o); *(LAS u32x4*)(dst + q4 * 16) = w; scr[q4] = w; }
        } else {
#pragma unroll
            for (int q4 = 0; q4 < 4; ++q4) *(LAS u32x4*)(dst + q4 * 16) = P.ra[q4];
        }
#pragma unroll
        for (int seg = 0; seg < 3; ++seg) { float x[8], xp[8]; unpack8(P.qa[seg], x); unpack8(P.qp[seg], xp);
#pragma unroll
            for (int e = 0; e < 8; ++e) { const float mm = e < 4 ? mq[seg][0][e] : mq[seg][1][e - 4]; const float s = x[e] + (xp[e] * pmask - x[e]) * mm; if (seg == 0) rs[e] = s; else if (seg == 1) ks[e] = s; else vs[e] = s; } }
    }
    BAR_LDS();
    if (next_unit < NUNIT) rwkv_pre_fetch<0>(F, next_unit, next_first, P, tid);
    {
        const LdsMat Yw{L + SL(0), LW}, Ya{L + SL(1), LW}, Yg{L + SL(2), 136};
        const LdsMat Xw{L + SL(10), LW}, Xa{L + SL(11), LW}, Xg{L + SL(12), 136};
        mm64<64>(Yw, Xw, wid, lane, [&](int a, int b0, f32x4 v) { *(LAS f32x4*)(L + SL(4) + ((size_t)a * 68 + b0) * 4) = v; });
        mm64<64>(Ya, Xa, wid, lane, [&](int a, int b0, f32x4 v) { *(LAS f32x4*)(L + SL(6) + ((size_t)a * 68 + b0) * 4) = v; });
        mm64<128>(Yg, Xg, wid, lane, [&](int a, int b0, f32x4 v) { *(LAS f32x4*)(L + SL(8) + ((size_t)a * 68 + b0) * 4) = v; });
    }
    BAR_LDS();
    float ld[8], kp[8], av[8], bv[8];
    {
        const int hc = h * 64 + j0;
        float wp[8], ap[8], gg[8], w0[8], a0[8], kkw[8], kaw[8], rk[8];
        *(f32x4*)&wp[0] = *(LAS f32x4*)(L + SL(4) + ((size_t)t * 68 + j0) * 4); *(f32x4*)&wp[4] = *(LAS f32x4*)(L + SL(4) + ((size_t)t * 68 + j0 + 4) * 4);
        *(f32x4*)&ap[0] = *(LAS f32x4*)(L + SL(6) + ((size_t)t * 68 + j0) * 4); *(f32x4*)&ap[4] = *(LAS f32x4*)(L + SL(6) + ((size_t)t * 68 + j0 + 4) * 4);
        *(f32x4*)&gg[0] = *(LAS f32x4*)(L + SL(8) + ((size_t)t * 68 + j0) * 4); *(f32x4*)&gg[4] = *(LAS f32x4*)(L + SL(8) + ((size_t)t * 68 + j0 + 4) * 4);
        *(f32x4*)&w0[0] = *(LAS const f32x4*)(par + 0 + hc); *(f32x4*)&w0[4] = *(LAS const f32x4*)(par + 0 + hc + 4);
        *(f32x4*)&a0[0] = *(LAS const f32x4*)(par + 512 + hc); *(f32x4*)&a0[4] = *(LAS const f32x4*)(par + 512 + hc + 4);
        *(f32x4*)&kkw[0] = *(LAS const f32x4*)(par + 1024 + hc); *(f32x4*)&kkw[4] = *(LAS const f32x4*)(par + 1024 + hc + 4);
        *(f32x4*)&kaw[0] = *(LAS const f32x4*)(par + 1536 + hc); *(f32x4*)&kaw[4] = *(LAS const f32x4*)(par + 1536 + hc + 4);
        *(f32x4*)&rk[0] = *(LAS const f32x4*)(par + 2048 + hc); *(f32x4*)&rk[4] = *(LAS const f32x4*)(par + 2048 + hc + 4);
        float ss = 0.f, bon = 0.f, kkv[8], eta[8];
#pragma unroll
        for (int e = 0; e < 8; ++e) {
            ld[e] = -0.60653065971f * fsigmoid(w0[e] + wp[e]);
            eta[e] = fsigmoid(a0[e] + ap[e]);
            kkv[e] = ks[e] * kkw[e]; ss += kkv[e] * kkv[e];
            kp[e] = ks[e] * (1.0f + (eta[e] - 1.0f) * kaw[e]);
            bon += rs[e] * kp[e] * rk[e];
        }
        ss += __shfl_xor(ss, 1); ss += __shfl_xor(ss, 2); ss += __shfl_xor(ss, 4);
        bon += __shfl_xor(bon, 1); bon += __shfl_xor(bon, 2); bon += __shfl_xor(bon, 4);
        const float inv = __builtin_amdgcn_rcpf(fmaxf(__builtin_amdgcn_sqrtf(ss), 1e-12f));
#pragma unroll
        for (int e = 0; e < 8; ++e) { const float kk = kkv[e] * inv; av[e] = -kk; bv[e] = kk * eta[e]; }
        if (jb == 0) ((float*)(F.ws + WS_BONUS))[(size_t)tg * 8 + h] = bon;
        *(u32x4*)((bf16_t*)(F.ws + WS_GBUF) + (size_t)tg * RW + hc) = pack8(gg);
    }
    float Lc[8];
#pragma unroll
    for (int e = 0; e < 8; ++e) { float x = ld[e];
        float y = __shfl_up(x, 8); if (lane >= 8) x += y;
        y = __shfl_up(x, 16); if (lane >= 16) x += y;
        y = __shfl_up(x, 32); if (lane >= 32) x += y;
        Lc[e] = x; }
    if (lane >= 56) {
#pragma unroll
        for (int e = 0; e < 8; ++e) XT[wid * 64 + j0 + e] = Lc[e]; }
    BAR_LDS();
    {
        float pre[8];
#pragma unroll
        for (int e = 0; e < 8; ++e) pre[e] = 0.f;
#pragma unroll
        for (int w = 0; w < 7; ++w) if (w < wid) { const f32x4 x0 = *(LAS const f32x4*)(XT + w * 64 + j0), x1 = *(LAS const f32x4*)(XT + w * 64 + j0 + 4);
#pragma unroll
            for (int e = 0; e < 4; ++e) { pre[e] += x0[e]; pre[4 + e] += x1[e]; } }
#pragma unroll
        for (int e = 0; e < 8; ++e) Lc[e] += pre[e];
    }
    if (t == 63) {
#pragma unroll
        for (int e = 0; e < 8; ++e) XT[512 + j0 + e] = fexp(Lc[e]); }
    {
        float o0[8], o1[8], o2[8], o3[8];
#pragma unroll
        for (int e = 0; e < 8; ++e) { const float ein = fexp(Lc[e]), eout = __builtin_amdgcn_rcpf(ein), eex = fexp(Lc[e] - ld[e]);
            o0[e] = rs[e] * ein; o1[e] = kp[e] * eout; o2[e] = av[e] * eex; o3[e] = bv[e] * eout; }
        const size_t off = ((size_t)t * LW + j0) * 2;
        *(LAS u32x4*)(L + SL(10) + off) = pack8(o0); *(LAS u32x4*)(L + SL(11) + off) = pack8(o1); *(LAS u32x4*)(L + SL(12) + off) = pack8(o2); *(LAS u32x4*)(L + SL(13) + off) = pack8(o3);
        *(LAS u32x4*)(L + SL(2) + off) = pack8(vs);
    }
    BAR_LDS();
    {
        const int srcs[4] = {12, 13, 11, 2}, dsts[4] = {4, 5, 6, 7};
#pragma unroll
        for (int q = 0; q < 4; ++q) { unsigned short hv[8];
#pragma unroll
            for (int e = 0; e < 8; ++e) hv[e] = *(LAS const unsigned short*)(L + SL(srcs[q]) + ((size_t)(8 * wid + e) * LW + lane) * 2);
            u32x4 w; w.x = hv[0] | ((unsigned)hv[1] << 16); w.y = hv[2] | ((unsigned)hv[3] << 16); w.z = hv[4] | ((unsigned)hv[5] << 16); w.w = hv[6] | ((unsigned)hv[7] << 16);
            *(LAS u32x4*)(L + SL(dsts[q]) + ((size_t)lane * LW + 8 * wid) * 2) = w;
        }
    }
    BAR_LDS();
    if (next_unit < NUNIT) rwkv_pre_fetch<1>(F, next_unit, next_first, P, tid);
    const size_t fsrc = ((size_t)(16 * (tid >> 7) + (tid & 15)) * LW + 32 * ((tid >> 6) & 1) + 8 * ((tid >> 4) & 3)) * 2;
    __builtin_nontemporal_store(*(LAS const u32x4*)(L + SL(7) + fsrc), (u32x4*)((bf16_t*)(F.ws + WS_VT) + (size_t)unit * 4096) + tid);
    {
        const LdsMat Rt{L + SL(10), LW}, Kt{L + SL(11), LW}, At{L + SL(12), LW}, Bt{L + SL(13), LW};
        f32x4 nd = (f32x4){0.f, 0.f, 0.f, 0.f}, ntd = nd;
        {
            int ln = lane, wd = wid; asm volatile("" : "+v"(ln), "+s"(wd));
            const int at = wd >> 1, bt0 = (wd & 1) * 2, fr = ln & 15, fq = ln >> 4, a = 16 * at + fr;
            bf16x8 yA[2], yK[2], yR[2], xB[2][2], xA[2][2], xK[2][2];
            ld_yf(At, at, fr, fq, yA); ld_xf(Bt, bt0, fr, fq, xB); ld_yf(Kt, at, fr, fq, yK); ld_xf(At, bt0, fr, fq, xA); ld_yf(Rt, at, fr, fq, yR); ld_xf(Kt, bt0, fr, fq, xK);
            const bool diag = bt0 == (at & 2);
            bf16x8 xd[2];
            if (diag) ld_yf(Bt, at, fr, fq, xd);
            f32x4 c0[2], c1[2], c2[2], c3[2];
            mm_f(yA, xB, c0); mm_f(yK, xA, c1); mm_f(yR, xB, c2); mm_f(yR, xK, c3);
            if (diag) {
                f32x4 v = (f32x4){0.f, 0.f, 0.f, 0.f};
#pragma unroll
                for (int s = 0; s < 2; ++s) v = __builtin_amdgcn_mfma_f32_16x16x32_bf16(yA[s], xd[s], v, 0, 0, 0);
#pragma unroll
                for (int e = 0; e < 4; ++e) v[e] = (fr < 4 * fq + e) ? v[e] : 0.f;
                nd = v; }
#pragma unroll
            for (int bi = 0; bi < 2; ++bi) { const int b0 = 16 * (bt0 + bi) + 4 * fq; f32x4 v0 = c0[bi], v1 = c1[bi], v2 = c2[bi], v3 = c3[bi];
#pragma unroll
                for (int e = 0; e < 4; ++e) { v0[e] = (b0 + e < a) ? v0[e] : 0.f; v1[e] = (a < b0 + e) ? v1[e] : 0.f; v2[e] = (b0 + e <= a) ? v2[e] : 0.f; v3[e] = (b0 + e <= a) ? v3[e] : 0.f; }
                st_lds4(L + SL(1), a, b0, v0); st_lds4(L + SL(2), a, b0, v1); st_lds4(L + SL(3), a, b0, v2); st_lds4(L + SL(8), a, b0, v3);
                if (bt0 + bi == at) ntd = v0; }
        }
        const int at = wid >> 1;
        if (((wid & 1) * 2 == (at & 2))) {
            const int fr = lane & 15, fq = lane >> 4;
            auto op = [](f32x4 v) { u32x4 w; w.x = cvt_pk_bf16(v[0], v[1]); w.y = cvt_pk_bf16(v[2], v[3]); w.z = 0u; w.w = 0u; return __builtin_bit_cast(bf16x8, w); };
            const f32x4 zero = (f32x4){0.f, 0.f, 0.f, 0.f};
            const f32x4 Lm = ntd, LT = nd;
            f32x4 Q = Lm;
#pragma unroll
            for (int e = 0; e < 4; ++e) Q[e] += (4 * fq + e == fr) ? 1.f : 0.f;
            const f32x4 L2 = __builtin_amdgcn_mfma_f32_16x16x32_bf16(op(LT), op(Lm), zero, 0, 0, 0), L2T = __builtin_amdgcn_mfma_f32_16x16x32_bf16(op(Lm), op(LT), zero, 0, 0, 0);
            Q = __builtin_amdgcn_mfma_f32_16x16x32_bf16(op(L2T), op(Q), Q, 0, 0, 0);
            const f32x4 L4 = __builtin_amdgcn_mfma_f32_16x16x32_bf16(op(L2T), op(L2), zero, 0, 0, 0), L4T = __builtin_amdgcn_mfma_f32_16x16x32_bf16(op(L2), op(L2T), zero, 0, 0, 0);
            Q = __builtin_amdgcn_mfma_f32_16x16x32_bf16(op(L4T), op(Q), Q, 0, 0, 0);
            const f32x4 L8T = __builtin_amdgcn_mfma_f32_16x16x32_bf16(op(L4), op(L4T), zero, 0, 0, 0);
            Q = __builtin_amdgcn_mfma_f32_16x16x32_bf16(op(L8T), op(Q), Q, 0, 0, 0);
            st_lds4(L + SL(9), 16 * at + fr, 4 * fq, Q);
        }
    }
    BAR_LDS();
    {
        const int fr = lane & 15, fq = lane >> 4;
        LAS const unsigned char* zsl = L + (wid < 4 ? SL(4) : SL(2)); LAS unsigned char* dsl = L + (wid < 4 ? SL(11) : SL(12));
        const int arow = 16 * (wid & 3) + fr;
        u32x2 zp[4];
#pragma unroll
        for (int c = 0; c < 4; ++c) {
            f32x4 acc = ld_lds4(zsl, arow, 16 * c + 4 * fq);
            if (c >= 1) {
                const u32x2 alo = *(LAS const u32x2*)(L + SL(1) + ((size_t)(16 * c + fr) * LW + 4 * fq) * 2), ahi = *(LAS const u32x2*)(L + SL(1) + ((size_t)(16 * c + fr) * LW + 16 + 4 * fq) * 2);
                u32x4 aw; aw.x = alo.x; aw.y = alo.y; aw.z = ahi.x; aw.w = ahi.y;
                u32x4 bw; bw.x = zp[0].x; bw.y = zp[0].y; bw.z = c >= 2 ? zp[1].x : 0u; bw.w = c >= 2 ? zp[1].y : 0u;
                acc = __builtin_amdgcn_mfma_f32_16x16x32_bf16(__builtin_bit_cast(bf16x8, aw), __builtin_bit_cast(bf16x8, bw), acc, 0, 0, 0); }
            if (c == 3) {
                const u32x2 alo = *(LAS const u32x2*)(L + SL(1) + ((size_t)(48 + fr) * LW + 32 + 4 * fq) * 2);
                u32x4 aw; aw.x = alo.x; aw.y = alo.y; aw.z = 0u; aw.w = 0u;
                u32x4 bw; bw.x = zp[2].x; bw.y = zp[2].y; bw.z = 0u; bw.w = 0u;
                acc = __builtin_amdgcn_mfma_f32_16x16x32_bf16(__builtin_bit_cast(bf16x8, aw), __builtin_bit_cast(bf16x8, bw), acc, 0, 0, 0); }
            const u32x2 dlo = *(LAS const u32x2*)(L + SL(9) + ((size_t)(16 * c + fr) * LW + 4 * fq) * 2);
            u32x4 aw; aw.x = dlo.x; aw.y = dlo.y; aw.z = 0u; aw.w = 0u;
            u32x4 bw; bw.x = cvt_pk_bf16(acc[0], acc[1]); bw.y = cvt_pk_bf16(acc[2], acc[3]); bw.z = 0u; bw.w = 0u;
            const f32x4 r = __builtin_amdgcn_mfma_f32_16x16x32_bf16(__builtin_bit_cast(bf16x8, aw), __builtin_bit_cast(bf16x8, bw), (f32x4){0.f, 0.f, 0.f, 0.f}, 0, 0, 0);
            zp[c].x = cvt_pk_bf16(r[0], r[1]); zp[c].y = cvt_pk_bf16(r[2], r[3]);
            *(LAS u32x2*)(dsl + ((size_t)arow * LW + 16 * c + 4 * fq) * 2) = zp[c];
        }
    }
    BAR_LDS();
    {
        const int sAT = 11, sAkT = 12, sHk = 0;
        const LdsMat AT{L + SL(sAT), LW}, AkT{L + SL(sAkT), LW}, AbrT{L + SL(3), LW}, BgT{L + SL(5), LW}, VTm{L + SL(7), LW};
        bf16_t* QRT = (bf16_t*)(F.ws + WS_QRT) + (size_t)unit * 4096; bf16_t* WYT = (bf16_t*)(F.ws + WS_WYT) + (size_t)unit * 4096;
        bf16_t* GTg = (bf16_t*)(F.dout + DO_GT) + (size_t)unit * (64 * GLD); bf16_t* Hg = (bf16_t*)(F.dout + DO_H) + (size_t)unit * (64 * GLD);
        {
            int ln = lane, wd = wid; asm volatile("" : "+v"(ln), "+s"(wd));
            const int at = wd >> 1, bt0 = (wd & 1) * 2, fr = ln & 15, fq = ln >> 4, a = 16 * at + fr;
            bf16x8 yA[2], yB[2], xT[2][2], xK[2][2];
            ld_yf(BgT, at, fr, fq, yB); ld_xf(AkT, bt0, fr, fq, xK); ld_yf(AbrT, at, fr, fq, yA); ld_xf(AT, bt0, fr, fq, xT);
            f32x4 eH[2], eR[2], eW[2];
#pragma unroll
            for (int bi = 0; bi < 2; ++bi) { const int b0 = 16 * (bt0 + bi) + 4 * fq; eH[bi] = ld_lds4(L + SL(6), a, b0); eR[bi] = ld_lds4(L + SL(10), a, b0); eW[bi] = ld_lds4(L + SL(8), a, b0); }
            const float gdiag = XT[512 + a];
            f32x4 cH[2], cQ[2], cW[2], cG[2];
            mm_f(yB, xK, cH); mm_f(yA, xT, cQ); mm_f(yA, xK, cW); mm_f(yB, xT, cG);
#pragma unroll
            for (int bi = 0; bi < 2; ++bi) { const int b0 = 16 * (bt0 + bi) + 4 * fq;
                st_lds4(L + SL(sHk), a, b0, (cH[bi] + eH[bi]) * gdiag);
                st_lds4(L + SL(1), a, b0, cQ[bi] + eR[bi]);
                st_lds4(L + SL(2), a, b0, cW[bi] + eW[bi]);
                f32x4 v = cG[bi];
#pragma unroll
                for (int e = 0; e < 4; ++e) v[e] += (b0 + e == a) ? 1.f : 0.f;
                st_lds4(L + SL(4), a, b0, v * gdiag); }
        }
        BAR_LDS();
        const LdsMat HkT{L + SL(sHk), LW};
        mm64<64>(VTm, HkT, wid, lane, [&](int a, int b0, f32x4 v) { st_lds4(L + SL(9), a, b0, v); });
        __builtin_nontemporal_store(*(LAS const u32x4*)(L + SL(1) + fsrc), (u32x4*)QRT + tid);
        __builtin_nontemporal_store(*(LAS const u32x4*)(L + SL(2) + fsrc), (u32x4*)WYT + tid);
        __builtin_nontemporal_store(*(LAS const u32x4*)(L + SL(4) + (size_t)tid * 16), (u32x4*)GTg + tid);
        if (tid < 64) __builtin_nontemporal_store(*(LAS const u32x4*)(L + SL(4) + (size_t)(512 + tid) * 16), (u32x4*)GTg + 512 + tid);
        if (next_unit < NUNIT) rwkv_pre_put_w(L, P, tid);
        BAR_LDS();
        __builtin_nontemporal_store(*(LAS const u32x4*)(L + SL(9) + (size_t)tid * 16), (u32x4*)Hg + tid);
        if (tid < 64) __builtin_nontemporal_store(*(LAS const u32x4*)(L + SL(9) + (size_t)(512 + tid) * 16), (u32x4*)Hg + 512 + tid);
    }
}

constexpr int RS_SLOT = 12 * 1024;
constexpr int RS_DEPTH = 8, RS_AHEAD = 6;
__device__ __forceinline__ void rwkv_scan_block(Frame& F, int item) {
    const int bh = item >> 2, qi = item & 3, lane = F.lane, fr = lane & 15, fq = lane >> 4, wid = F.wave;
    const char* GTg = (const char*)(F.dout + DO_GT) + (size_t)bh * 64 * (64 * GLD * 2);
    const char* Hg = (const char*)(F.dout + DO_H) + (size_t)bh * 64 * (64 * GLD * 2) + (size_t)qi * (16 * GLD * 2);
    bf16_t* SST = (bf16_t*)(F.dout + DO_SST) + (size_t)bh * 64 * 4096;
    LAS unsigned char* L = F.lds;
    auto issue = [&](int c) {
        if (wid >= 1) {
            LAS unsigned char* slot = L + (c & (RS_DEPTH - 1)) * RS_SLOT;
#pragma unroll
            for (int k = 0; k < 2; ++k) { const int pc = (wid - 1) + 7 * k;
                if (pc < 12) {
                    const char* src;
                    if (pc < 9) src = GTg + (size_t)c * (64 * GLD * 2) + pc * 1024 + lane * 16;
                    else { int off = (pc - 9) * 1024 + lane * 16; off = off > 2304 - 16 ? 2304 - 16 : off; src = Hg + (size_t)c * (64 * GLD * 2) + off; }
                    __builtin_amdgcn_global_load_lds((const unsigned*)src, (LAS unsigned*)(slot + pc * 1024), 16, 0, 0); } }
        }
    };
    f32x4 acc[4];
#pragma unroll
    for (int mt = 0; mt < 4; ++mt) acc[mt] = (f32x4){0.f, 0.f, 0.f, 0.f};
#pragma unroll 1
    for (int c = 0; c < RS_AHEAD; ++c) issue(c);
#pragma unroll 1
    for (int c = 0; c < NCH; ++c) {
        if (c + RS_AHEAD < NCH) issue(c + RS_AHEAD);
        if (c + RS_AHEAD < NCH) { if (wid >= 1 && wid <= 5) asm volatile("s_waitcnt vmcnt(12)" ::: "memory"); else if (wid >= 6) asm volatile("s_waitcnt vmcnt(6)" ::: "memory"); }
        else if (wid >= 1) asm volatile("s_waitcnt vmcnt(0)" ::: "memory");
        __builtin_amdgcn_s_barrier(); asm volatile("" ::: "memory");
        if (wid == 0) {
            LAS const unsigned char* slot = L + (c & (RS_DEPTH - 1)) * RS_SLOT;
            u32x2 ga[4][2][2], hv[4];
#pragma unroll
            for (int mt = 0; mt < 4; ++mt) {
#pragma unroll
                for (int s = 0; s < 2; ++s)
#pragma unroll
                    for (int hh = 0; hh < 2; ++hh) ga[mt][s][hh] = *(LAS const u32x2*)(slot + ((16 * mt + fr) * GLD + 16 * (2 * s + hh) + 4 * fq) * 2);
                hv[mt] = *(LAS const u32x2*)(slot + 9216 + (fr * GLD + 16 * mt + 4 * fq) * 2); }
            bf16_t* Sc = SST + (size_t)c * 4096; u32x2 sp[4];
#pragma unroll
            for (int mt = 0; mt < 4; ++mt) { sp[mt].x = cvt_pk_bf16(acc[mt][0], acc[mt][1]); sp[mt].y = cvt_pk_bf16(acc[mt][2], acc[mt][3]);
                *(u32x2*)(Sc + ((size_t)((qi * 2 + (mt >> 1)) * 64 + (2 * (mt & 1) + (fq >> 1)) * 16 + fr)) * 8 + 4 * (fq & 1)) = sp[mt]; }
            bf16x8 sb[2];
#pragma unroll
            for (int s = 0; s < 2; ++s) { u32x4 w; w.x = sp[2 * s].x; w.y = sp[2 * s].y; w.z = sp[2 * s + 1].x; w.w = sp[2 * s + 1].y; sb[s] = __builtin_bit_cast(bf16x8, w); }
#pragma unroll
            for (int mt = 0; mt < 4; ++mt) { f32x4 a = (f32x4){bf_lo(hv[mt].x), bf_hi(hv[mt].x), bf_lo(hv[mt].y), bf_hi(hv[mt].y)};
#pragma unroll
                for (int s = 0; s < 2; ++s) { u32x4 w; w.x = ga[mt][s][0].x; w.y = ga[mt][s][0].y; w.z = ga[mt][s][1].x; w.w = ga[mt][s][1].y;
                    a = __builtin_amdgcn_mfma_f32_16x16x32_bf16(__builtin_bit_cast(bf16x8, w), sb[s], a, 0, 0, 0); }
                acc[mt] = a; }
            asm volatile("s_waitcnt lgkmcnt(0)" ::: "memory");
        }
    }
    asm volatile("s_waitcnt vmcnt(0)" ::: "memory");
    __builtin_amdgcn_s_barrier(); asm volatile("" ::: "memory");
}
__device__ __forceinline__ void s5_scan_block(Frame& F, int gb) {
    const int g = gb >> 3, b = gb & 7, p = F.lane, w = F.wave;
    const float* aL = (const float*)(F.ws + WS_AL) + g * 128; const float ar = aL[2 * p], ai = aL[2 * p + 1];
    bf16_t* UG = (bf16_t*)(F.ws + WS_UG) + ((size_t)g * S5ROWS + b * 256 + 32 * w) * UGLD + 256 + 2 * p;
    LAS float* E = (LAS float*)(F.lds + XTRA_OFF);
    LAS const float* SLl = (LAS const float*)F.lds;
    f32x2 l[32];
#pragma unroll
    for (int k = 0; k < 32; ++k) { const int row = 32 * w + k; l[k] = *(LAS const f32x2*)(SLl + row * 128 + ((((p >> 1) ^ (row & 15)) << 2) | ((p & 1) << 1))); }
    float sr = 0.f, si = 0.f;
#pragma unroll
    for (int k = 0; k < 32; ++k) { const float nr = ar * sr - ai * si + l[k].x, ni = ar * si + ai * sr + l[k].y; l[k].x = sr; l[k].y = si; sr = nr; si = ni; }
    E[(w * 64 + p) * 2] = sr; E[(w * 64 + p) * 2 + 1] = si;
    float pr = ar, pi = ai;
#pragma unroll
    for (int q = 0; q < 5; ++q) { const float nr = pr * pr - pi * pi, ni = 2.f * pr * pi; pr = nr; pi = ni; }
    asm volatile("s_waitcnt lgkmcnt(0)" ::: "memory"); __builtin_amdgcn_s_barrier(); asm volatile("" ::: "memory");
    float cr = 0.f, ci = 0.f;
#pragma unroll
    for (int w2 = 0; w2 < 7; ++w2) { if (w2 < w) { const float er = E[(w2 * 64 + p) * 2], ei = E[(w2 * 64 + p) * 2 + 1]; const float nr = pr * cr - pi * ci + er, ni = pr * ci + pi * cr + ei; cr = nr; ci = ni; } }
#pragma unroll
    for (int k = 0; k < 32; ++k) { *(unsigned*)(UG + (size_t)k * UGLD) = cvt_pk_bf16(l[k].x + cr, l[k].y + ci); const float nr = ar * cr - ai * ci, ni = ar * ci + ai * cr; cr = nr; ci = ni; }
    asm volatile("s_waitcnt lgkmcnt(0)" ::: "memory"); __builtin_amdgcn_s_barrier(); asm volatile("" ::: "memory");
}
struct OutY { bf16x8 yq[2], yw[2]; u32x2 gv[4]; float bon; };
__device__ __forceinline__ void rwkv_out_loady(Frame& F, int unit, int at, OutY& Lq) {
    const int lane = F.lane, fr = lane & 15, fq = lane >> 4;
    const int bh = unit >> 6, c = unit & 63, b = bh >> 3, h = bh & 7;
    const bf16_t* QRT = (const bf16_t*)(F.ws + WS_QRT) + (size_t)unit * 4096; const bf16_t* WYT = (const bf16_t*)(F.ws + WS_WYT) + (size_t)unit * 4096;
#pragma unroll
    for (int s = 0; s < 2; ++s) { Lq.yq[s] = __builtin_nontemporal_load((const bf16x8*)(QRT + (size_t)((at * 2 + s) * 64 + lane) * 8)); Lq.yw[s] = __builtin_nontemporal_load((const bf16x8*)(WYT + (size_t)((at * 2 + s) * 64 + lane) * 8)); }
    const int tl = c * 64 + 16 * at + fr, tg = b * SEQ + tl;
    const bf16_t* gb = (const bf16_t*)(F.ws + WS_GBUF) + (size_t)tg * RW + h * 64;
    Lq.bon = ((const float*)(F.ws + WS_BONUS))[(size_t)tg * 8 + h];
#pragma unroll
    for (int bt = 0; bt < 4; ++bt) { const int i0 = 16 * bt + 4 * fq; Lq.gv[bt] = *(const u32x2*)(gb + i0); }
}
__device__ __forceinline__ void rwkv_out_comp(Frame& F, int unit, int at, const bf16x8 (&xs)[2][4], const bf16x8 (&xv)[2][4], const OutY& Lq) {
    const int lane = F.lane, fr = lane & 15, fq = lane >> 4;
    const int bh = unit >> 6, c = unit & 63, b = bh >> 3, h = bh & 7;
    f32x4 lw[4], lb[4];
#pragma unroll
    for (int bt = 0; bt < 4; ++bt) { const int i0 = 16 * bt + 4 * fq; lw[bt] = *(const f32x4*)(F.in[I_LNW] + h * 64 + i0); lb[bt] = *(const f32x4*)(F.in[I_LNB] + h * 64 + i0); }
    f32x4 bv4[4];
    {
        const unsigned bb = cvt_pk_bf16(Lq.bon, Lq.bon); const bool mine = fq == 2 * (at & 1) + (fr >> 3); const int jw = (fr & 7) >> 1; const unsigned half = (fr & 1) ? (bb & 0xffff0000u) : (bb & 0xffffu);
        u32x4 dw; dw.x = (mine && jw == 0) ? half : 0u; dw.y = (mine && jw == 1) ? half : 0u; dw.z = (mine && jw == 2) ? half : 0u; dw.w = (mine && jw == 3) ? half : 0u;
        const bf16x8 df = __builtin_bit_cast(bf16x8, dw);
#pragma unroll
        for (int bt = 0; bt < 4; ++bt) bv4[bt] = __builtin_amdgcn_mfma_f32_16x16x32_bf16((at >> 1) ? xv[1][bt] : xv[0][bt], df, (f32x4){0.f, 0.f, 0.f, 0.f}, 0, 0, 0);
    }
    f32x4 acc[4];
#pragma unroll
    for (int bt = 0; bt < 4; ++bt) acc[bt] = (f32x4){0.f, 0.f, 0.f, 0.f};
#pragma unroll
    for (int s = 0; s < 2; ++s)
#pragma unroll
        for (int bt = 0; bt < 4; ++bt) {
            acc[bt] = __builtin_amdgcn_mfma_f32_16x16x32_bf16(xs[s][bt], Lq.yq[s], acc[bt], 0, 0, 0);
            acc[bt] = __builtin_amdgcn_mfma_f32_16x16x32_bf16(xv[s][bt], Lq.yw[s], acc[bt], 0, 0, 0); }
    float s1 = 0.f;
#pragma unroll
    for (int bt = 0; bt < 4; ++bt) s1 += (acc[bt][0] + acc[bt][1]) + (acc[bt][2] + acc[bt][3]);
    s1 += __shfl_xor(s1, 16); s1 += __shfl_xor(s1, 32);
    const float mean = s1 * (1.f / 64.f); float s2 = 0.f;
#pragma unroll
    for (int bt = 0; bt < 4; ++bt) { const f32x4 d = acc[bt] - mean; s2 += (d[0] * d[0] + d[1] * d[1]) + (d[2] * d[2] + d[3] * d[3]); }
    s2 += __shfl_xor(s2, 16); s2 += __shfl_xor(s2, 32);
    const float rstd = __builtin_amdgcn_rsqf(s2 * (1.f / 64.f) + 64e-5f);
    const int tl = c * 64 + 16 * at + fr, tg = b * SEQ + tl;
    bf16_t* YRS = (bf16_t*)(F.dout + DO_YRS) + (size_t)tg * D + h * 64;
#pragma unroll
    for (int bt = 0; bt < 4; ++bt) { const int i0 = 16 * bt + 4 * fq;
        const u32x2 gv = Lq.gv[bt];
        const float gg[4] = {bf_lo(gv.x), bf_hi(gv.x), bf_lo(gv.y), bf_hi(gv.y)};
        float o[4];
#pragma unroll
        for (int e = 0; e < 4; ++e) o[e] = ((acc[bt][e] - mean) * rstd * lw[bt][e] + lb[bt][e] + bv4[bt][e]) * gg[e];
        u32x2 w; w.x = cvt_pk_bf16(o[0], o[1]); w.y = cvt_pk_bf16(o[2], o[3]); *(u32x2*)(YRS + i0) = w; }
}
__device__ __forceinline__ void rwkv_out_units(Frame& F) {
    const int lane = F.lane, fr = lane & 15, fq = lane >> 4;
    for (int unit = F.vcu * NWAVES + F.wave; unit < NUNIT; unit += F.G * NWAVES) {
        const bf16_t* VT = (const bf16_t*)(F.ws + WS_VT) + (size_t)unit * 4096; const bf16_t* SST = (const bf16_t*)(F.dout + DO_SST) + (size_t)unit * 4096;
        bf16x8 xs[2][4], xv[2][4]; OutY A, B;
#pragma unroll
        for (int s = 0; s < 2; ++s)
#pragma unroll
            for (int bt = 0; bt < 4; ++bt) { xs[s][bt] = __builtin_nontemporal_load((const bf16x8*)(SST + (size_t)((bt * 2 + s) * 64 + lane) * 8)); xv[s][bt] = __builtin_nontemporal_load((const bf16x8*)(VT + (size_t)((bt * 2 + s) * 64 + lane) * 8)); }
        rwkv_out_loady(F, unit, 0, A); rwkv_out_loady(F, unit, 1, B); __builtin_amdgcn_sched_barrier(0);
        rwkv_out_comp(F, unit, 0, xs, xv, A); __builtin_amdgcn_sched_barrier(0); rwkv_out_loady(F, unit, 2, A); __builtin_amdgcn_sched_barrier(0);
        rwkv_out_comp(F, unit, 1, xs, xv, B); __builtin_amdgcn_sched_barrier(0); rwkv_out_loady(F, unit, 3, B); __builtin_amdgcn_sched_barrier(0);
        rwkv_out_comp(F, unit, 2, xs, xv, A); __builtin_amdgcn_sched_barrier(0);
        rwkv_out_comp(F, unit, 3, xs, xv, B); __builtin_amdgcn_sched_barrier(0);
    }
}

__device__ __forceinline__ void p8_rows(Frame& F) {
    const int gw = F.vcu * NWAVES + F.wave, NGW = F.G * NWAVES, lane = F.lane;
    const bf16_t* MX = (const bf16_t*)(F.ws + WS_MIXED); const float* ST = (const float*)(F.ws + WS_STAT1); bf16_t* H2 = (bf16_t*)(F.ws + WS_H2); float* X1 = (float*)F.dout;
    f32x4 gp[4];
#pragma unroll
    for (int j = 0; j < 4; ++j) gp[j] = *(const f32x4*)(F.in[I_NMPOST] + 256 * j + 4 * lane);
    for (int m0 = gw; m0 < T; m0 += 2 * NGW) {
        int mm[2] = {m0, (m0 + NGW < T) ? m0 + NGW : m0};
        f32x4 xv[2][4]; u32x2 mw[2][4]; float st[2];
#pragma unroll
        for (int q = 0; q < 2; ++q) { st[q] = (lane < 16) ? ST[(size_t)mm[q] * 16 + lane] : 0.f;
#pragma unroll
            for (int j = 0; j < 4; ++j) { const int col = 256 * j + 4 * lane; xv[q][j] = __builtin_nontemporal_load((const f32x4*)(F.in[I_X] + (size_t)mm[q] * D + col)); mw[q][j] = __builtin_nontemporal_load((const u32x2*)(MX + (size_t)mm[q] * D + col)); } }
#pragma unroll
        for (int q = 0; q < 2; ++q) {
            const float rstd1 = __builtin_amdgcn_rsqf(wave_sum(st[q]) * (1.f / D) + 1e-6f);
            f32x4 v[4]; float s = 0.f;
#pragma unroll
            for (int j = 0; j < 4; ++j) { const int col = 256 * j + 4 * lane;
                v[j].x = xv[q][j].x + bf_lo(mw[q][j].x) * rstd1 * gp[j].x; v[j].y = xv[q][j].y + bf_hi(mw[q][j].x) * rstd1 * gp[j].y; v[j].z = xv[q][j].z + bf_lo(mw[q][j].y) * rstd1 * gp[j].z; v[j].w = xv[q][j].w + bf_hi(mw[q][j].y) * rstd1 * gp[j].w;
                s += (v[j].x * v[j].x + v[j].y * v[j].y) + (v[j].z * v[j].z + v[j].w * v[j].w);
                }
            const float rstd2 = __builtin_amdgcn_rsqf(wave_sum(s) * (1.f / D) + 1e-6f);
#pragma unroll
            for (int j = 0; j < 4; ++j) { u32x2 w; w.x = cvt_pk_bf16(v[j].x * rstd2, v[j].y * rstd2); w.y = cvt_pk_bf16(v[j].z * rstd2, v[j].w * rstd2); *(u32x2*)(H2 + (size_t)mm[q] * D + 256 * j + 4 * lane) = w; }
        }
    }
}
__device__ __forceinline__ void p12_rows(Frame& F) {
    const int gw = F.vcu * NWAVES + F.wave, NGW = F.G * NWAVES, lane = F.lane;
    const bf16_t* FB = (const bf16_t*)(F.ws + WS_F); const bf16_t* MX = (const bf16_t*)(F.ws + WS_MIXED);
    const float* ST1 = (const float*)(F.ws + WS_STAT1); const float* ST2 = (const float*)(F.ws + WS_STAT2); float* OUT = (float*)F.dout;
    f32x4 gp[4], gq[4];
#pragma unroll
    for (int j = 0; j < 4; ++j) { gp[j] = *(const f32x4*)(F.in[I_NMPOST] + 256 * j + 4 * lane); gq[j] = *(const f32x4*)(F.in[I_NFPOST] + 256 * j + 4 * lane); }
    for (int m0 = gw; m0 < T; m0 += 2 * NGW) {
        int mm[2] = {m0, (m0 + NGW < T) ? m0 + NGW : m0};
        f32x4 xv[2][4]; u32x2 mw[2][4], fw[2][4]; float s1[2], s2[2];
#pragma unroll
        for (int q = 0; q < 2; ++q) { s1[q] = (lane < 16) ? ST1[(size_t)mm[q] * 16 + lane] : 0.f; s2[q] = (lane < 16) ? ST2[(size_t)mm[q] * 16 + lane] : 0.f;
#pragma unroll
            for (int j = 0; j < 4; ++j) { const int col = 256 * j + 4 * lane; xv[q][j] = __builtin_nontemporal_load((const f32x4*)(F.in[I_X] + (size_t)mm[q] * D + col));
                mw[q][j] = __builtin_nontemporal_load((const u32x2*)(MX + (size_t)mm[q] * D + col)); fw[q][j] = __builtin_nontemporal_load((const u32x2*)(FB + (size_t)mm[q] * D + col)); } }
#pragma unroll
        for (int q = 0; q < 2; ++q) {
            const float rstd1 = __builtin_amdgcn_rsqf(wave_sum(s1[q]) * (1.f / D) + 1e-6f), rstd3 = __builtin_amdgcn_rsqf(wave_sum(s2[q]) * (1.f / D) + 1e-6f);
#pragma unroll
            for (int j = 0; j < 4; ++j) { const int col = 256 * j + 4 * lane; f32x4 o;
                o.x = xv[q][j].x + bf_lo(mw[q][j].x) * rstd1 * gp[j].x; o.y = xv[q][j].y + bf_hi(mw[q][j].x) * rstd1 * gp[j].y; o.z = xv[q][j].z + bf_lo(mw[q][j].y) * rstd1 * gp[j].z; o.w = xv[q][j].w + bf_hi(mw[q][j].y) * rstd1 * gp[j].w;
                o.x += bf_lo(fw[q][j].x) * rstd3 * gq[j].x; o.y += bf_hi(fw[q][j].x) * rstd3 * gq[j].y; o.z += bf_lo(fw[q][j].y) * rstd3 * gq[j].z; o.w += bf_hi(fw[q][j].y) * rstd3 * gq[j].w;
                __builtin_nontemporal_store(o, (f32x4*)(OUT + (size_t)mm[q] * D + col)); }
        }
    }
}

#ifndef MK_PER_PHASE
#define MK_PER_PHASE 0
#endif
constexpr int NPHASE = 12;
struct Args { const float* in[35]; float* out; unsigned char* ws; int ph_lo, ph_hi; };
static_assert(sizeof(Args) == 35 * 8 + 8 + 8 + 8, "Args has no padding");

__device__ __forceinline__ bool phase_begin(Frame& F) { unsigned long long z = 0; asm volatile("" : "+s"(z), "+v"(F.tid)); F.ws = F.ws0 + z; F.dout = F.dout0 + z;     F.lane = F.tid & 63; F.wave = __builtin_amdgcn_readfirstlane(F.tid >> 6); return true; }
__global__ void __launch_bounds__(NWAVES * 64, 2) fwd_kernel(Args args) {
    extern __shared__ __attribute__((aligned(16))) unsigned char lds_raw[];
    Frame F;
    F.lds = (LAS unsigned char*)lds_raw;
    F.MISC = (volatile LAS unsigned*)(F.lds + MISC_OFF);
    F.tid = threadIdx.x; F.lane = F.tid & 63; F.wave = __builtin_amdgcn_readfirstlane(F.tid >> 6);
    F.G = gridDim.x; { const int bx = blockIdx.x; F.vcu = (F.G % 8 == 0) ? (bx % 8) * (F.G / 8) + bx / 8 : bx; }
    F.ws0 = args.ws; F.dout0 = (unsigned char*)args.out; F.ws = F.ws0; F.dout = F.dout0; F.ctl = (gu32*)(args.ws + WS_CTL);
    F.in = (InTab)__builtin_amdgcn_kernarg_segment_ptr();
    for (int u = F.tid; u < (LDS_BYTES - LDSCTL_OFF) / 4; u += NWAVES * 64) ((LAS unsigned*)(F.lds + LDSCTL_OFF))[u] = 0u;
    __syncthreads();
    XcdBarrier bar; bar.bar = (unsigned*)(F.ctl + CW_BAR); bar.x = 0; bar.st = nullptr;
    if (!MK_PER_PHASE) bar = xcd_barrier_post((unsigned*)(F.ctl + CW_BAR), F.MISC + 8);
    const int lo = args.ph_lo, hi = args.ph_hi;
#ifndef PHMASK
#define PHMASK 0xffffffffu
#endif
#define IN(k) (((PHMASK >> (k)) & 1u) && lo <= (k) && (k) < hi && phase_begin(F))
#ifndef REPMASK
#define REPMASK 0u
#endif
#define REPS(k) ((((REPMASK) >> (k)) & 1u) ? 2 : 1)
#define PH(k) for (int rep_ = 0; rep_ < REPS(k); ++rep_, (rep_ < REPS(k) ? xcd_barrier(bar) : (void)0))
#define INQ(k) (lo <= (k) && (k) < hi)
#define SEAM(k) do { if (INQ(k) && INQ((k) + 1)) xcd_barrier(bar); } while (0)
#define WSB(off) ((bf16_t*)(F.ws + (off)))
    const int bx = (int)blockIdx.x;

    PH(0) if (IN(0)) { p0_prologue(F); }
    SEAM(0);
    PH(1) if (IN(1)) {
        pg8::Gemm g{D, D, D, 0}; pg8::StaticOrder S; S.init(WSB(WS_XN), WSB(WS_WIN), D, D, T, NIN, F.G, bx);
        EpiInProj E{WSB(WS_PR), WSB(WS_UG), WSB(WS_GATES), F.in[I_BGATE], 0};
        pg8::gemm_phase<EpiInProj, pg8::StaticOrder, true>(F.lds, g, S, E, F.tid);
        { const int rem = ((T / 256) * (NIN / 256)) % F.G;
          if (rem == 0) p0_late_mats(F, bx * NWAVES + F.wave, F.G * NWAVES); else if (bx >= rem) p0_late_mats(F, (bx - rem) * NWAVES + F.wave, (F.G - rem) * NWAVES); }
    }
    SEAM(1);
    PH(2) if (IN(2)) {
        PrePf pf;
        if (F.vcu < NB * NCH) { rwkv_pre_fetch<2>(F, (((F.vcu >> 6) * NHEAD) << 6) + (F.vcu & 63), true, pf, F.tid); rwkv_pre_put_w(F.lds, pf, F.tid); }
        {
            LAS f32x4* TB = (LAS f32x4*)(F.lds + XTRA_OFF + 4096);
            if (F.tid < NRW / 4) TB[F.tid] = ((const f32x4*)F.in[I_MU])[F.tid];
            const int pq = F.tid >> 7, pi = F.tid & 127;
            const float* psrc = pq == 0 ? F.in[I_W0] : pq == 1 ? F.in[I_A0] : pq == 2 ? F.in[I_KK] : F.in[I_KA];
            TB[NRW / 4 + F.tid] = ((const f32x4*)psrc)[pi];
            if (F.tid < 128) TB[NRW / 4 + 512 + F.tid] = ((const f32x4*)F.in[I_RK])[F.tid];
            BAR_LDS();
        }
        for (int pc = F.vcu; pc < NB * NCH; pc += F.G) {
#pragma unroll 1
            for (int hh = 0; hh < NHEAD; ++hh) { const int bq = pc >> 6, cq = pc & 63, u = ((bq * NHEAD + hh) << 6) + cq;
                const int un = (hh < NHEAD - 1) ? u + 64 : ((pc + F.G < NB * NCH) ? ((((pc + F.G) >> 6) * NHEAD) << 6) + ((pc + F.G) & 63) : NUNIT);
                rwkv_pre_unit(F, u, un, hh == 0, hh == NHEAD - 1, pf); } }
        BAR_LDS();
    }
    SEAM(2);
    PH(3) if (IN(3)) {
        for (int gb = F.vcu; gb < S5G * NB; gb += F.G) {
            pg8::Gemm g{256, UGLD, 256, 0}; S5One S{WSB(WS_UG), WSB(WS_B1A), 256, gb}; EpiSlocLds E{(LAS float*)F.lds, 0};
            pg8::gemm_phase<EpiSlocLds, S5One, true>(F.lds, g, S, E, F.tid);
            asm volatile("s_waitcnt lgkmcnt(0)" ::: "memory"); __builtin_amdgcn_s_barrier(); asm volatile("" ::: "memory");
            s5_scan_block(F, gb); }
        for (int it = F.vcu; it < NB * NHEAD * 4; it += F.G) rwkv_scan_block(F, it);
    }
    SEAM(3);
    PH(4) if (IN(4)) {
        rwkv_out_units(F);
        VM_WAIT(); __syncthreads();
        pg8::Gemm g{384, UGLD, 384, 0}; S5Order S{WSB(WS_UG), WSB(WS_B1B), 384, F.G, bx};
        pg8::EpiGen8<FS5Out> E{FS5Out{WSB(WS_YSP)}, 0};
        pg8::gemm_phase<pg8::EpiGen8<FS5Out>, S5Order, true>(F.lds, g, S, E, F.tid);
    }
    SEAM(4);
    PH(5) if (IN(5)) {
        pg8::Gemm g{RW, RW, RW, 1}; pg8::StaticOrder S; S.init(WSB(WS_YSP), WSB(WS_WGLU), RW, RW, T, RW, F.G, bx); S.tstepA = (size_t)16 * 256 * 2;
        EpiGlu E{WSB(WS_YSP), (bf16_t*)(F.dout + DO_YRS), F.in[I_BGLU], 0};
        pg8::gemm_phase<EpiGlu, pg8::StaticOrder, true>(F.lds, g, S, E, F.tid);
    }
    SEAM(5);
    PH(6) if (IN(6)) {
        pg8::Gemm g{D, D, D, 0}; pg8::StaticOrder S; S.init((const bf16_t*)(F.dout + DO_YRS), WSB(WS_WBRS), D, D, T, D, F.G, bx);
        EpiMerge E{WSB(WS_GATES), WSB(WS_MERGED), RW / 64};
        pg8::gemm_phase<EpiMerge, pg8::StaticOrder, true>(F.lds, g, S, E, F.tid);
    }
    SEAM(6);
    PH(7) if (IN(7)) {
        pg8::Gemm g{D, D, D, 0}; pg8::StaticOrder S; S.init(WSB(WS_MERGED), WSB(WS_WOUT), D, D, T, D, F.G, bx);
        EpiRowStat E{WSB(WS_MIXED), (float*)(F.ws + WS_STAT1), 0};
        pg8::gemm_phase<EpiRowStat, pg8::StaticOrder, false>(F.lds, g, S, E, F.tid);
    }
    SEAM(7);
    PH(8) if (IN(8)) { p8_rows(F);
        for (size_t i = (size_t)bx * 512 + F.tid; i < HZ_BYTES / 16; i += (size_t)F.G * 512) ((u32x4*)(F.ws + WS_HZ))[i] = (u32x4){0u, 0u, 0u, 0u}; }
    SEAM(8);
    PH(9) if (IN(9)) {
        pg8::Gemm g{D, D, D, 0}; UpOrder S{WSB(WS_H2), WSB(WS_WUP), F.G, bx};
        EpiConvAct E{WSB(WS_ACT), F.in[I_CONVW], F.in[I_CONVB], (LAS unsigned*)(F.lds + XTRA_OFF), (unsigned long long*)(F.ws + WS_HZ), (unsigned*)(F.ctl + 2), 0};
        pg8::gemm_phase<EpiConvAct, UpOrder, true>(F.lds, g, S, E, F.tid);
    }
    SEAM(9);
    PH(10) if (IN(10)) {
        pg8::Gemm g{FF, FF, FF, 0}; pg8::StaticOrder S; S.init(WSB(WS_ACT), WSB(WS_WDN), FF, FF, T, D, F.G, bx);
        EpiRowStat E{WSB(WS_F), (float*)(F.ws + WS_STAT2), 0};
        pg8::gemm_phase<EpiRowStat, pg8::StaticOrder, false>(F.lds, g, S, E, F.tid);
    }
    SEAM(10);
    if (IN(11)) p12_rows(F);
#undef IN
#undef INQ
#undef SEAM
#undef WSB
}

extern "C" void kernel_launch(void* const* d_in, const int* in_sizes, int n_in, void* d_out, int out_size, void* d_ws, size_t ws_size, hipStream_t stream) {
    static int grid = 0;
    if (grid == 0) {
        if (n_in != 35 || in_sizes[0] != T * D || out_size != T * D || ws_size < WS_END) { fprintf(stderr, "kernel_launch: unexpected shapes: n_in %d in0 %d out %d ws %zu (need %zu)\n", n_in, n_in > 0 ? in_sizes[0] : -1, out_size, ws_size, (size_t)WS_END); grid = -1; return; }
        int dev = 0, cus = 0, per_cu = 0;
        if (hipGetDevice(&dev) != hipSuccess || hipDeviceGetAttribute(&cus, hipDeviceAttributeMultiprocessorCount, dev) != hipSuccess) { fprintf(stderr, "kernel_launch: device query failed\n"); grid = -1; return; }
        if (hipFuncSetAttribute((const void*)fwd_kernel, hipFuncAttributeMaxDynamicSharedMemorySize, LDS_BYTES) != hipSuccess) { fprintf(stderr, "kernel_launch: hipFuncSetAttribute failed\n"); grid = -1; return; }
        if (hipOccupancyMaxActiveBlocksPerMultiprocessor(&per_cu, (const void*)fwd_kernel, NWAVES * 64, LDS_BYTES) != hipSuccess || per_cu < 1) fprintf(stderr, "kernel_launch: occupancy query reports %d blocks per CU\n", per_cu);
        (void)hipGetLastError();
        grid = cus;
    }
    if (grid < 0) return;
    if (hipMemsetAsync((char*)d_ws + WS_CTL, 0, CTL_ZERO_BYTES, stream) != hipSuccess) { fprintf(stderr, "kernel_launch: memset failed\n"); return; }
    Args a{};
    for (int i = 0; i < 35; ++i) a.in[i] = (const float*)d_in[i];
    a.out = (float*)d_out; a.ws = (unsigned char*)d_ws;
#if MK_PER_PHASE
    for (int ph = 0; ph < NPHASE; ++ph) { a.ph_lo = ph; a.ph_hi = ph + 1; hipLaunchKernelGGL(fwd_kernel, dim3(grid), dim3(NWAVES * 64), LDS_BYTES, stream, a); }
#else
    a.ph_lo = 0; a.ph_hi = NPHASE;
    hipLaunchKernelGGL(fwd_kernel, dim3(grid), dim3(NWAVES * 64), LDS_BYTES, stream, a);
#endif
    const hipError_t le = hipPeekAtLastError();
    if (le != hipSuccess) fprintf(stderr, "kernel_launch: launch failed: %s\n", hipGetErrorName(le));
}
```

Measured before the change: 1.379 ms.

## Fuse S5 output GEMM into scan phase, precompute gate ratio, reuse normalized rows for residual

The S5 output GEMM moves into the scan phase per group block, which removes one phase seam. The gate epilogue now stores sigmoid(gA)/sigmoid(gB) and sigmoid(gB) instead of the two raw sigmoids, which cuts reciprocals in the merge epilogue. The residual passes rebuild x from the bf16 normalized rows plus stored RMS scales instead of re-reading fp32 x and the mixed output. The workspace is relaid out, writes use buffer stores and nontemporal hints, and the split ratio changes. Rebuilding the residual from bf16 data lowers precision, and removing the seam after phase 4 risks ordering bugs.

```diff
diff --git a/kernel.hip b/kernel.hip
--- a/kernel.hip
+++ b/kernel.hip
@@ -33,22 +33,24 @@
 constexpr size_t WS_WEND = WS_AL + (size_t)S5G * 64 * 2 * 4;
 static_assert(WS_WEND <= 44 * MiB, "weights region");
 constexpr size_t WS_XN = 44 * MiB;
-constexpr size_t WS_QRT = 44 * MiB, WS_WYT = 76 * MiB;
-constexpr size_t WS_MERGED = 44 * MiB, WS_H2 = 44 * MiB, WS_F = 44 * MiB;
+constexpr size_t WS_WYT = 396 * MiB;
+constexpr size_t WS_R0 = 501 * MiB;
+constexpr size_t WS_MERGED = 140 * MiB, WS_H2 = 44 * MiB, WS_F = 372 * MiB;
+constexpr size_t WS_R2 = 370 * MiB;
 constexpr size_t WS_PR = 108 * MiB;
 constexpr size_t WS_MIXED = 304 * MiB, WS_STAT1 = 368 * MiB;
 constexpr size_t WS_ACT = 108 * MiB;
 constexpr size_t WS_STAT2 = 284 * MiB;
 constexpr size_t WS_UG = 220 * MiB;
 constexpr size_t WS_GATES = 268 * MiB;
-constexpr size_t WS_SLOC = 396 * MiB, WS_YSP = 396 * MiB;
+constexpr size_t WS_SLOC = 396 * MiB, WS_YSP = 108 * MiB;
 constexpr size_t WS_GBUF = 428 * MiB;
 constexpr size_t WS_BONUS = 460 * MiB;
 constexpr size_t WS_VT = 461 * MiB;
 constexpr size_t WS_LRSCR = 493 * MiB;
 constexpr size_t WS_Z = 336 * MiB;
 constexpr size_t WS_END = 512 * MiB;
-constexpr size_t DO_H = 0, DO_GT = 36 * MiB, DO_SST = 96 * MiB, DO_YRS = 0;
+constexpr size_t DO_H = 0, DO_GT = 32 * MiB, DO_QRT = 64 * MiB, DO_SST = 96 * MiB, DO_YRS = 0;
 constexpr int GLD = 72;
 
 constexpr int CW_BAR = 4096, CW_HF = 32768, CW_XNQ = 64;
@@ -67,6 +69,7 @@
 __device__ __forceinline__ float bf_hi(unsigned w) { return __uint_as_float(w & 0xffff0000u); }
 __device__ __forceinline__ float bf1(bf16_t h) { return __uint_as_float((unsigned)h << 16); }
 __device__ __forceinline__ float fexp(float x) { return __builtin_amdgcn_exp2f(x * 1.44269504089f); }
+__device__ __forceinline__ float fden(float x) { return 1.0f + __builtin_amdgcn_exp2f(-1.44269504089f * x); }
 __device__ __forceinline__ float fsigmoid(float x) { return __builtin_amdgcn_rcpf(1.0f + __builtin_amdgcn_exp2f(-1.44269504089f * x)); }
 __device__ __forceinline__ float ftanh(float x) { return 1.0f - 2.0f * __builtin_amdgcn_rcpf(1.0f + __builtin_amdgcn_exp2f(2.88539008178f * x)); }
 __device__ __forceinline__ float fgelu(float x) { const float u = 0.7978845608f * (x + 0.044715f * x * x * x); return x * fsigmoid(2.0f * u); }
@@ -77,6 +80,13 @@
     for (int o = 1; o < 64; o <<= 1) v += __shfl_xor(v, o);
     return v;
 }
+
+typedef unsigned v4u_t __attribute__((__vector_size__(16)));
+typedef unsigned v2u_t __attribute__((__vector_size__(8)));
+typedef __amdgpu_buffer_rsrc_t rsrc_t;
+__device__ __forceinline__ rsrc_t mk_rsrc(const void* base) { return __builtin_amdgcn_make_buffer_rsrc((void*)base, 0, 0x7fffffff, 0x00020000); }
+__device__ __forceinline__ void st16_wt(rsrc_t r, unsigned byte_off, u32x4 v) { __builtin_amdgcn_raw_buffer_store_b128(__builtin_bit_cast(v4u_t, v), r, (int)byte_off, 0, 16); }
+__device__ __forceinline__ void st8_wt(rsrc_t r, unsigned byte_off, u32x2 v) { __builtin_amdgcn_raw_buffer_store_b64(__builtin_bit_cast(v2u_t, v), r, (int)byte_off, 0, 16); }
 
 #define XB_TMO      128
 #define XB_XCNT(j)  (256  + 64 * (j))
@@ -303,6 +313,10 @@
         const int pn = (32 * nb) >> 8, within = (32 * nb) & 255;
         src0 = (within < 128 ? 0 : FF - 128) + 128 * pn + within;
     }
+    if (mtx.kind == 2 && 32 * nb >= NRW + RW) {
+        const int d = 32 * nb - (NRW + RW), q = d >> 8, within = d & 255;
+        src0 = (NRW + RW) + (within < 128 ? 0 : D - 128) + 128 * q + within;
+    }
     p0_transpose_item(F.in[mtx.in_idx], mtx.N, 64 * kb, src0, (bf16_t*)(F.ws + mtx.dst), mtx.ldt, 32 * nb, mtx.koff, mtx.scale_idx >= 0 ? F.in[mtx.scale_idx] : nullptr, scr, F.lane);
 }
 __device__ __forceinline__ void p0_s5_group(Frame& F, int g) {
@@ -388,12 +402,12 @@
         LAS float* scr = (LAS float*)(F.lds + F.wave * 16384);
         const int gw = (F.G > S5G ? F.vcu - S5G : F.vcu) * NWAVES + F.wave, NGW = (F.G > S5G ? F.G - S5G : F.G) * NWAVES;
         int base = 0;
-        DO_MAT(I_WIN, D, NIN, D, 0, 0, WS_WIN, I_NMPRE);
+        DO_MAT(I_WIN, D, NIN, D, 0, 2, WS_WIN, I_NMPRE);
         DO_MAT(I_W2, 64, RW, 64, 0, 0, WS_W2T, -1); DO_MAT(I_A2, 64, RW, 64, 0, 0, WS_A2T, -1); DO_MAT(I_G2, 128, RW, 128, 0, 0, WS_G2T, -1);
     }
     {
-        bf16_t* XN = (bf16_t*)(F.ws + WS_XN);
-        const int nch = T / 4, split = (F.G > S5G) ? nch / 2 : 0;
+        bf16_t* XN = (bf16_t*)(F.ws + WS_XN); const rsrc_t xnrc = mk_rsrc(XN);
+        const int nch = T / 4, split = (F.G > S5G) ? (nch / 4) * 3 : 0;
 #pragma unroll 1
         for (int pass = 0; pass < 2; ++pass) {
             if (pass == 0 && (s5wg || split == 0)) continue;
@@ -412,10 +426,9 @@
 #pragma unroll
                     for (int j = 0; j < 4; ++j) s[q] += (v[q][j].x * v[q][j].x + v[q][j].y * v[q][j].y) + (v[q][j].z * v[q][j].z + v[q][j].w * v[q][j].w); }
 #pragma unroll
-                for (int q = 0; q < 4; ++q) { const float r = 1.0f / sqrtf(wave_sum(s[q]) * (1.f / D) + 1e-6f);
-                    GAS u32x2* o = (GAS u32x2*)(XN + (size_t)(m + q) * D) + F.lane;
-#pragma unroll
-                    for (int j = 0; j < 4; ++j) { u32x2 w; w.x = cvt_pk_bf16(v[q][j].x * r, v[q][j].y * r); w.y = cvt_pk_bf16(v[q][j].z * r, v[q][j].w * r); o[64 * j] = w; } }
+                for (int q = 0; q < 4; ++q) { const float sq = sqrtf(wave_sum(s[q]) * (1.f / D) + 1e-6f), r = 1.0f / sq; if (F.lane == 0) ((float*)(F.ws + WS_R0))[m + q] = sq;
+#pragma unroll
+                    for (int j = 0; j < 4; ++j) { u32x2 w; w.x = cvt_pk_bf16(v[q][j].x * r, v[q][j].y * r); w.y = cvt_pk_bf16(v[q][j].z * r, v[q][j].w * r); st8_wt(xnrc, (unsigned)(((m + q) * D + 256 * j + 4 * F.lane) * 2), w); } }
             }
         }
     }
@@ -426,25 +439,36 @@
     bf16_t* PR; bf16_t* UG; bf16_t* GT; const float* bg; int mid_t;
     __device__ __forceinline__ void mid(f32x4 (&)[2][2][4][2], const pg8::Unit&, int, int, int, int) const {}
     __device__ __forceinline__ void operator()(const f32x4 (&acc)[2][2][4][2], const pg8::Unit& u, int wr, int wc, int fr, int fq) const {
-        f32x4 b0[2], b1[2];
         if (u.pn >= 9) {
-#pragma unroll
-            for (int bj = 0; bj < 2; ++bj) { const int gc = (u.pn - 9) * 256 + bj * 128 + wc * 32 + 8 * fq; b0[bj] = *(const f32x4*)(bg + gc); b1[bj] = *(const f32x4*)(bg + gc + 4); } }
+            const int ch = (u.pn - 9) * 128 + wc * 32 + 8 * fq;
+            f32x4 br[2], bs[2];
+#pragma unroll
+            for (int n = 0; n < 2; ++n) { br[n] = *(const f32x4*)(bg + ch + 4 * n); bs[n] = *(const f32x4*)(bg + D + ch + 4 * n); }
+            bf16_t* RH = GT + ((size_t)(u.pm * 8 + (u.pn - 9)) << 15) + (((wr * 4 + wc) * 8) << 9) + (fq * 16 + fr) * 8;
+#pragma unroll
+            for (int ai = 0; ai < 2; ++ai)
+#pragma unroll
+                for (int m = 0; m < 4; ++m) { float rho[8], gs[8];
+#pragma unroll
+                    for (int n = 0; n < 2; ++n)
+#pragma unroll
+                        for (int e = 0; e < 4; ++e) { const float dr = fden(acc[ai][0][m][n][e] + br[n][e]), ds = fden(acc[ai][1][m][n][e] + bs[n][e]);
+                            gs[4 * n + e] = __builtin_amdgcn_rcpf(ds); rho[4 * n + e] = ds * __builtin_amdgcn_rcpf(dr); }
+                    __builtin_nontemporal_store(pack8(rho), (u32x4*)(RH + ((ai * 4 + m) << 9)));
+                    __builtin_nontemporal_store(pack8(gs), (u32x4*)(RH + ((size_t)32 << 20) + ((ai * 4 + m) << 9)));
+                    __builtin_amdgcn_sched_barrier(0); }
+            return;
+        }
 #pragma unroll
         for (int ai = 0; ai < 2; ++ai)
 #pragma unroll
             for (int m = 0; m < 4; ++m) { const int row = u.pm * 256 + ai * 128 + wr * 64 + m * 16 + fr;
 #pragma unroll
                 for (int bj = 0; bj < 2; ++bj) { const int cl = bj * 128 + wc * 32 + 8 * fq; const f32x4 v0 = acc[ai][bj][m][0], v1 = acc[ai][bj][m][1]; u32x4 w;
-                    if (u.pn < 7) { w.x = cvt_pk_bf16(v0[0], v0[1]); w.y = cvt_pk_bf16(v0[2], v0[3]); w.z = cvt_pk_bf16(v1[0], v1[1]); w.w = cvt_pk_bf16(v1[2], v1[3]);
-                        *(u32x4*)(PR + (size_t)row * NRW + u.pn * 256 + cl) = w; }
-                    else if (u.pn < 9) { const int cr = (u.pn - 7) * 256 + cl, g = cr >> 4, c0 = cr & 15;
-                        w.x = cvt_pk_bf16(v0[0], v0[1]); w.y = cvt_pk_bf16(v0[2], v0[3]); w.z = cvt_pk_bf16(v1[0], v1[1]); w.w = cvt_pk_bf16(v1[2], v1[3]);
-                        *(u32x4*)(UG + ((size_t)g * S5ROWS + (row >> 4)) * UGLD + (row & 15) * 16 + c0) = w; }
-                    else { const int gc = (u.pn - 9) * 256 + cl;
-                        w.x = cvt_pk_bf16(fsigmoid(v0[0] + b0[bj][0]), fsigmoid(v0[1] + b0[bj][1])); w.y = cvt_pk_bf16(fsigmoid(v0[2] + b0[bj][2]), fsigmoid(v0[3] + b0[bj][3]));
-                        w.z = cvt_pk_bf16(fsigmoid(v1[0] + b1[bj][0]), fsigmoid(v1[1] + b1[bj][1])); w.w = cvt_pk_bf16(fsigmoid(v1[2] + b1[bj][2]), fsigmoid(v1[3] + b1[bj][3]));
-                        __builtin_nontemporal_store(w, (u32x4*)(GT + ((size_t)(u.pm * 8 + (u.pn - 9)) << 16) + (((wr * 4 + wc) * 16 + (ai * 4 + m) * 2 + bj) << 9) + (fq * 16 + fr) * 8)); } }
+                    w.x = cvt_pk_bf16(v0[0], v0[1]); w.y = cvt_pk_bf16(v0[2], v0[3]); w.z = cvt_pk_bf16(v1[0], v1[1]); w.w = cvt_pk_bf16(v1[2], v1[3]);
+                    if (u.pn < 7) __builtin_nontemporal_store(w, (u32x4*)(PR + (size_t)row * NRW + u.pn * 256 + cl));
+                    else { const int cr = (u.pn - 7) * 256 + cl, g = cr >> 4, c0 = cr & 15;
+                        *(u32x4*)(UG + ((size_t)g * S5ROWS + (row >> 4)) * UGLD + (row & 15) * 16 + c0) = w; } }
                 __builtin_amdgcn_sched_barrier(0); }
     }
 };
@@ -497,36 +521,38 @@
     static constexpr bool PERM = true, HAS_MID = true;
     const bf16_t* GT; bf16_t* O; int mid_t;
     __device__ __forceinline__ void mid(f32x4 (&acc)[2][2][4][2], const pg8::Unit& u, int wr, int wc, int fr, int fq) const {
-        unsigned vo = (unsigned)((((wr * 4 + wc) * 16) << 9) + (fq * 16 + fr) * 8) * 2u; asm volatile("" : "+v"(vo));
-        const char* gr = (const char*)(GT + ((size_t)(u.pm * 8 + u.pn) << 16)); const char* gs = (const char*)(GT + ((size_t)(u.pm * 8 + 4 + u.pn) << 16));
+        unsigned vo = (unsigned)((((wr * 4 + wc) * 8) << 9) + (fq * 16 + fr) * 8) * 2u; asm volatile("" : "+v"(vo));
+        const char* rh = (const char*)(GT + ((size_t)(u.pm * 8 + 2 * u.pn) << 15));
+        u32x4 A[2][4][2];
+        auto ld = [&](int ai) {
+#pragma unroll
+            for (int m = 0; m < 4; ++m)
+#pragma unroll
+                for (int bj = 0; bj < 2; ++bj) A[ai][m][bj] = __builtin_nontemporal_load((const u32x4*)(rh + vo + (unsigned)(((bj << 15) + ((ai * 4 + m) << 9)) * 2)));
+        };
+        ld(0);
+#pragma unroll
+        for (int ai = 0; ai < 2; ++ai) {
+            if (ai == 0) ld(1);
+            __builtin_amdgcn_sched_barrier(0);
+#pragma unroll
+            for (int m = 0; m < 4; ++m)
+#pragma unroll
+                for (int bj = 0; bj < 2; ++bj) { const u32x4 a = A[ai][m][bj]; const unsigned aw[4] = {a.x, a.y, a.z, a.w};
+#pragma unroll
+                    for (int h = 0; h < 4; ++h) { acc[ai][bj][m][h >> 1][2 * (h & 1)] *= bf_lo(aw[h]); acc[ai][bj][m][h >> 1][2 * (h & 1) + 1] *= bf_hi(aw[h]); } }
+            __builtin_amdgcn_sched_barrier(0);
+        }
+    }
+    __device__ __forceinline__ void operator()(const f32x4 (&acc)[2][2][4][2], const pg8::Unit& u, int wr, int wc, int fr, int fq) const {
+        const bf16_t* gs = GT + ((size_t)32 << 20) + ((size_t)(u.pm * 8 + 2 * u.pn) << 15) + (((wr * 4 + wc) * 8) << 9) + (fq * 16 + fr) * 8;
+        u32x4 gv[2][4][2];
 #pragma unroll
         for (int ai = 0; ai < 2; ++ai)
 #pragma unroll
-            for (int m = 0; m < 4; ++m) {
-                u32x4 a[2], b[2];
-#pragma unroll
-                for (int bj = 0; bj < 2; ++bj) { const unsigned go = vo + (unsigned)((((ai * 4 + m) * 2 + bj) << 9) * 2); a[bj] = __builtin_nontemporal_load((const u32x4*)(gr + go)); b[bj] = __builtin_nontemporal_load((const u32x4*)(gs + go)); }
-                __builtin_amdgcn_sched_barrier(0);
-#pragma unroll
-                for (int bj = 0; bj < 2; ++bj) {
-                    const unsigned aw[4] = {a[bj].x, a[bj].y, a[bj].z, a[bj].w}, bw[4] = {b[bj].x, b[bj].y, b[bj].z, b[bj].w};
-#pragma unroll
-                    for (int h = 0; h < 4; ++h) {
-                        acc[ai][bj][m][h >> 1][2 * (h & 1)] *= bf_lo(aw[h]) * __builtin_amdgcn_rcpf(bf_lo(bw[h]));
-                        acc[ai][bj][m][h >> 1][2 * (h & 1) + 1] *= bf_hi(aw[h]) * __builtin_amdgcn_rcpf(bf_hi(bw[h])); } }
-                __builtin_amdgcn_sched_barrier(0);
-            }
-    }
-    __device__ __forceinline__ void operator()(const f32x4 (&acc)[2][2][4][2], const pg8::Unit& u, int wr, int wc, int fr, int fq) const {
-        const size_t lo = ((size_t)((wr * 4 + wc) * 16) << 9) + (fq * 16 + fr) * 8;
-        const bf16_t* gs = GT + ((size_t)(u.pm * 8 + 4 + u.pn) << 16) + lo;
-        u32x4 gv[2][4][2];
-#pragma unroll
-        for (int ai = 0; ai < 2; ++ai)
-#pragma unroll
             for (int m = 0; m < 4; ++m)
 #pragma unroll
-                for (int bj = 0; bj < 2; ++bj) gv[ai][m][bj] = __builtin_nontemporal_load((const u32x4*)(gs + (((ai * 4 + m) * 2 + bj) << 9)));
+                for (int bj = 0; bj < 2; ++bj) gv[ai][m][bj] = __builtin_nontemporal_load((const u32x4*)(gs + (bj << 15) + ((ai * 4 + m) << 9)));
 #pragma unroll
         for (int ai = 0; ai < 2; ++ai)
 #pragma unroll
@@ -642,7 +668,7 @@
                 outp[n].x = cvt_pk_bf16(o[0], o[1]); outp[n].y = cvt_pk_bf16(o[2], o[3]);
             }
             const int r = 128 * ai + 64 * wr + 16 * m + fr;
-            { u32x4 w4; w4.x = outp[0].x; w4.y = outp[0].y; w4.z = outp[1].x; w4.w = outp[1].y; *(u32x4*)(ACT + ((size_t)(b * SEQ + t0 + r)) * FF + ch0) = w4; }
+            { u32x4 w4; w4.x = outp[0].x; w4.y = outp[0].y; w4.z = outp[1].x; w4.w = outp[1].y; __builtin_nontemporal_store(w4, (u32x4*)(ACT + ((size_t)(b * SEQ + t0 + r)) * FF + ch0)); }
             __builtin_amdgcn_sched_barrier(0);
         }
     }
@@ -659,7 +685,7 @@
                 for (int bj = 0; bj < 2; ++bj) { const int col = u.pn * 256 + bj * 128 + wc * 32 + 8 * fq; const f32x4 v0 = acc[ai][bj][m][0], v1 = acc[ai][bj][m][1]; u32x4 w;
                     s += (v0[0] * v0[0] + v0[1] * v0[1]) + (v0[2] * v0[2] + v0[3] * v0[3]) + (v1[0] * v1[0] + v1[1] * v1[1]) + (v1[2] * v1[2] + v1[3] * v1[3]);
                     w.x = cvt_pk_bf16(v0[0], v0[1]); w.y = cvt_pk_bf16(v0[2], v0[3]); w.z = cvt_pk_bf16(v1[0], v1[1]); w.w = cvt_pk_bf16(v1[2], v1[3]);
-                    __builtin_nontemporal_store(w, (u32x4*)(O + (size_t)row * D + col)); }
+                    *(u32x4*)(O + (size_t)row * D + col) = w; }
                 s += __shfl_xor(s, 16); s += __shfl_xor(s, 32);
                 if (fq == 0) STAT[(size_t)row * 16 + u.pn * 4 + wc] = s; }
     }
@@ -774,13 +800,13 @@
     const bf16_t* prow = (const bf16_t*)(F.ws + WS_PR) + (size_t)tg * NRW; const bf16_t* pprv = hasprev ? prow - NRW : prow;
     if constexpr (PART != 1) {
 #pragma unroll
-        for (int seg = 0; seg < 3; ++seg) { const int col = seg * 512 + h * 64 + j0; P.qa[seg] = *(const u32x4*)(prow + col); P.qp[seg] = *(const u32x4*)(pprv + col); }
+        for (int seg = 0; seg < 3; ++seg) { const int col = seg * 512 + h * 64 + j0; P.qa[seg] = __builtin_nontemporal_load((const u32x4*)(prow + col)); P.qp[seg] = *(const u32x4*)(pprv + col); }
     }
     if constexpr (PART == 0) return;
     const u32x4* scr = (const u32x4*)(F.ws + WS_LRSCR) + ((size_t)F.vcu * 512 + tid) * 4;
-    const u32x4* pa = lr_first ? (const u32x4*)(prow + 1536 + jb * 32) : scr; const u32x4* pp = lr_first ? (const u32x4*)(pprv + 1536 + jb * 32) : scr;
-#pragma unroll
-    for (int q4 = 0; q4 < 4; ++q4) { P.ra[q4] = pa[q4]; P.rp[q4] = pp[q4]; }
+#pragma unroll
+    for (int q4 = 0; q4 < 4; ++q4) { const u32x4* pa = lr_first ? (const u32x4*)(prow + 1536 + q4 * 64 + jb * 8) : scr + q4; const u32x4* pp = lr_first ? (const u32x4*)(pprv + 1536 + q4 * 64 + jb * 8) : scr + q4;
+        P.ra[q4] = *pa; P.rp[q4] = *pp; }
     P.wt[0] = ((const u32x4*)(F.ws + WS_W2T) + (size_t)h * 512)[tid]; P.wt[1] = ((const u32x4*)(F.ws + WS_A2T) + (size_t)h * 512)[tid];
     P.wt[2] = ((const u32x4*)(F.ws + WS_G2T) + (size_t)h * 1024)[tid]; P.wt[3] = ((const u32x4*)(F.ws + WS_G2T) + (size_t)h * 1024)[512 + tid];
 }
@@ -805,27 +831,27 @@
     LAS const float* par = mu + NRW;
     float rs[8], ks[8], vs[8];
     {
-        const int c0 = 1536 + jb * 32;
         const float pmask = hasprev ? 1.f : 0.f;
         f32x4 mq[3][2];
 #pragma unroll
         for (int seg = 0; seg < 3; ++seg) { const int col = seg * 512 + h * 64 + j0; mq[seg][0] = *(LAS const f32x4*)(mu + col); mq[seg][1] = *(LAS const f32x4*)(mu + col + 4); }
-        LAS unsigned char* dst = (jb < 2) ? (L + SL(0) + ((size_t)t * LW + jb * 32) * 2) : (jb < 4) ? (L + SL(1) + ((size_t)t * LW + (jb - 2) * 32) * 2) : (L + SL(2) + ((size_t)t * 136 + (jb - 4) * 32) * 2);
+        LAS unsigned char* dst[4] = {L + SL(0) + ((size_t)t * LW + j0) * 2, L + SL(1) + ((size_t)t * LW + j0) * 2, L + SL(2) + ((size_t)t * 136 + j0) * 2, L + SL(2) + ((size_t)t * 136 + 64 + j0) * 2};
         u32x4* scr = (u32x4*)(F.ws + WS_LRSCR) + ((size_t)F.vcu * 512 + tid) * 4;
         if (lr_first) {
             f32x4 ma[4][2];
 #pragma unroll
-            for (int q4 = 0; q4 < 4; ++q4) { ma[q4][0] = *(LAS const f32x4*)(mu + c0 + q4 * 8); ma[q4][1] = *(LAS const f32x4*)(mu + c0 + q4 * 8 + 4); }
+            for (int q4 = 0; q4 < 4; ++q4) { ma[q4][0] = *(LAS const f32x4*)(mu + 1536 + q4 * 64 + j0); ma[q4][1] = *(LAS const f32x4*)(mu + 1536 + q4 * 64 + j0 + 4); }
 #pragma unroll
             for (int q4 = 0; q4 < 4; ++q4) { float x[8], xp[8], o[8]; unpack8(P.ra[q4], x); unpack8(P.rp[q4], xp);
 #pragma unroll
                 for (int e = 0; e < 8; ++e) { const float mm = e < 4 ? ma[q4][0][e] : ma[q4][1][e - 4]; const float s = x[e] + (xp[e] * pmask - x[e]) * mm;
-                    const float ex = __builtin_amdgcn_exp2f((jb < 2 ? 2.88539008178f : -1.44269504089f) * s), rc = __builtin_amdgcn_rcpf(1.0f + ex);
-                    o[e] = jb < 2 ? 1.0f - 2.0f * rc : (jb < 4 ? s : rc); }
-                const u32x4 w = pack8(o); *(LAS u32x4*)(dst + q4 * 16) = w; scr[q4] = w; }
+                    if (q4 == 1) o[e] = s;
+                    else { const float ex = __builtin_amdgcn_exp2f((q4 == 0 ? 2.88539008178f : -1.44269504089f) * s), rc = __builtin_amdgcn_rcpf(1.0f + ex);
+                        o[e] = q4 == 0 ? 1.0f - 2.0f * rc : rc; } }
+                const u32x4 w = pack8(o); *(LAS u32x4*)(dst[q4]) = w; scr[q4] = w; }
         } else {
 #pragma unroll
-            for (int q4 = 0; q4 < 4; ++q4) *(LAS u32x4*)(dst + q4 * 16) = P.ra[q4];
+            for (int q4 = 0; q4 < 4; ++q4) *(LAS u32x4*)(dst[q4]) = P.ra[q4];
         }
 #pragma unroll
         for (int seg = 0; seg < 3; ++seg) { float x[8], xp[8]; unpack8(P.qa[seg], x); unpack8(P.qp[seg], xp);
@@ -868,7 +894,7 @@
         const float inv = __builtin_amdgcn_rcpf(fmaxf(__builtin_amdgcn_sqrtf(ss), 1e-12f));
 #pragma unroll
         for (int e = 0; e < 8; ++e) { const float kk = kkv[e] * inv; av[e] = -kk; bv[e] = kk * eta[e]; }
-        if (jb == 0) ((float*)(F.ws + WS_BONUS))[(size_t)tg * 8 + h] = bon;
+        if (jb == 0) ((float*)(F.ws + WS_BONUS))[(size_t)unit * 64 + t] = bon;
         *(u32x4*)((bf16_t*)(F.ws + WS_GBUF) + (size_t)tg * RW + hc) = pack8(gg);
     }
     float Lc[8];
@@ -996,8 +1022,9 @@
     {
         const int sAT = 11, sAkT = 12, sHk = 0;
         const LdsMat AT{L + SL(sAT), LW}, AkT{L + SL(sAkT), LW}, AbrT{L + SL(3), LW}, BgT{L + SL(5), LW}, VTm{L + SL(7), LW};
-        bf16_t* QRT = (bf16_t*)(F.ws + WS_QRT) + (size_t)unit * 4096; bf16_t* WYT = (bf16_t*)(F.ws + WS_WYT) + (size_t)unit * 4096;
-        bf16_t* GTg = (bf16_t*)(F.dout + DO_GT) + (size_t)unit * (64 * GLD); bf16_t* Hg = (bf16_t*)(F.dout + DO_H) + (size_t)unit * (64 * GLD);
+        bf16_t* QRT = (bf16_t*)(F.dout + DO_QRT) + (size_t)unit * 4096; bf16_t* WYT = (bf16_t*)(F.ws + WS_WYT) + (size_t)unit * 4096;
+        bf16_t* GTg = (bf16_t*)(F.dout + DO_GT) + (size_t)unit * 4096; bf16_t* Hg = (bf16_t*)(F.dout + DO_H) + (size_t)unit * 4096;
+        const int grow = tid >> 3, gch = tid & 7; const size_t gsrc = ((size_t)grow * LW + gch * 8) * 2; const int gdst = grow * 8 + (gch ^ ((grow >> 1) & 7));
         {
             int ln = lane, wd = wid; asm volatile("" : "+v"(ln), "+s"(wd));
             const int at = wd >> 1, bt0 = (wd & 1) * 2, fr = ln & 15, fq = ln >> 4, a = 16 * at + fr;
@@ -1024,21 +1051,19 @@
         mm64<64>(VTm, HkT, wid, lane, [&](int a, int b0, f32x4 v) { st_lds4(L + SL(9), a, b0, v); });
         __builtin_nontemporal_store(*(LAS const u32x4*)(L + SL(1) + fsrc), (u32x4*)QRT + tid);
         __builtin_nontemporal_store(*(LAS const u32x4*)(L + SL(2) + fsrc), (u32x4*)WYT + tid);
-        __builtin_nontemporal_store(*(LAS const u32x4*)(L + SL(4) + (size_t)tid * 16), (u32x4*)GTg + tid);
-        if (tid < 64) __builtin_nontemporal_store(*(LAS const u32x4*)(L + SL(4) + (size_t)(512 + tid) * 16), (u32x4*)GTg + 512 + tid);
+        __builtin_nontemporal_store(*(LAS const u32x4*)(L + SL(4) + gsrc), (u32x4*)GTg + gdst);
         if (next_unit < NUNIT) rwkv_pre_put_w(L, P, tid);
         BAR_LDS();
-        __builtin_nontemporal_store(*(LAS const u32x4*)(L + SL(9) + (size_t)tid * 16), (u32x4*)Hg + tid);
-        if (tid < 64) __builtin_nontemporal_store(*(LAS const u32x4*)(L + SL(9) + (size_t)(512 + tid) * 16), (u32x4*)Hg + 512 + tid);
-    }
-}
-
-constexpr int RS_SLOT = 12 * 1024;
+        __builtin_nontemporal_store(*(LAS const u32x4*)(L + SL(9) + gsrc), (u32x4*)Hg + gdst);
+    }
+}
+
+constexpr int RS_SLOT = 10 * 1024;
 constexpr int RS_DEPTH = 8, RS_AHEAD = 6;
 __device__ __forceinline__ void rwkv_scan_block(Frame& F, int item) {
     const int bh = item >> 2, qi = item & 3, lane = F.lane, fr = lane & 15, fq = lane >> 4, wid = F.wave;
-    const char* GTg = (const char*)(F.dout + DO_GT) + (size_t)bh * 64 * (64 * GLD * 2);
-    const char* Hg = (const char*)(F.dout + DO_H) + (size_t)bh * 64 * (64 * GLD * 2) + (size_t)qi * (16 * GLD * 2);
+    const char* GTg = (const char*)(F.dout + DO_GT) + (size_t)bh * 64 * 8192;
+    const char* Hg = (const char*)(F.dout + DO_H) + (size_t)bh * 64 * 8192 + (size_t)qi * 2048;
     bf16_t* SST = (bf16_t*)(F.dout + DO_SST) + (size_t)bh * 64 * 4096;
     LAS unsigned char* L = F.lds;
     auto issue = [&](int c) {
@@ -1046,10 +1071,8 @@
             LAS unsigned char* slot = L + (c & (RS_DEPTH - 1)) * RS_SLOT;
 #pragma unroll
             for (int k = 0; k < 2; ++k) { const int pc = (wid - 1) + 7 * k;
-                if (pc < 12) {
-                    const char* src;
-                    if (pc < 9) src = GTg + (size_t)c * (64 * GLD * 2) + pc * 1024 + lane * 16;
-                    else { int off = (pc - 9) * 1024 + lane * 16; off = off > 2304 - 16 ? 2304 - 16 : off; src = Hg + (size_t)c * (64 * GLD * 2) + off; }
+                if (pc < 10) {
+                    const char* src = (pc < 8) ? GTg + (size_t)c * 8192 + pc * 1024 + lane * 16 : Hg + (size_t)c * 8192 + (pc - 8) * 1024 + lane * 16;
                     __builtin_amdgcn_global_load_lds((const unsigned*)src, (LAS unsigned*)(slot + pc * 1024), 16, 0, 0); } }
         }
     };
@@ -1061,7 +1084,7 @@
 #pragma unroll 1
     for (int c = 0; c < NCH; ++c) {
         if (c + RS_AHEAD < NCH) issue(c + RS_AHEAD);
-        if (c + RS_AHEAD < NCH) { if (wid >= 1 && wid <= 5) asm volatile("s_waitcnt vmcnt(12)" ::: "memory"); else if (wid >= 6) asm volatile("s_waitcnt vmcnt(6)" ::: "memory"); }
+        if (c + RS_AHEAD < NCH) { if (wid >= 1 && wid <= 3) asm volatile("s_waitcnt vmcnt(12)" ::: "memory"); else if (wid >= 4) asm volatile("s_waitcnt vmcnt(6)" ::: "memory"); }
         else if (wid >= 1) asm volatile("s_waitcnt vmcnt(0)" ::: "memory");
         __builtin_amdgcn_s_barrier(); asm volatile("" ::: "memory");
         if (wid == 0) {
@@ -1072,8 +1095,8 @@
 #pragma unroll
                 for (int s = 0; s < 2; ++s)
 #pragma unroll
-                    for (int hh = 0; hh < 2; ++hh) ga[mt][s][hh] = *(LAS const u32x2*)(slot + ((16 * mt + fr) * GLD + 16 * (2 * s + hh) + 4 * fq) * 2);
-                hv[mt] = *(LAS const u32x2*)(slot + 9216 + (fr * GLD + 16 * mt + 4 * fq) * 2); }
+                    for (int hh = 0; hh < 2; ++hh) ga[mt][s][hh] = *(LAS const u32x2*)(slot + (16 * mt + fr) * 128 + (((2 * (2 * s + hh) + (fq >> 1)) ^ ((fr >> 1) & 7)) << 4) + (fq & 1) * 8);
+                hv[mt] = *(LAS const u32x2*)(slot + 8192 + fr * 128 + (((2 * mt + (fq >> 1)) ^ ((fr >> 1) & 7)) << 4) + (fq & 1) * 8); }
             bf16_t* Sc = SST + (size_t)c * 4096; u32x2 sp[4];
 #pragma unroll
             for (int mt = 0; mt < 4; ++mt) { sp[mt].x = cvt_pk_bf16(acc[mt][0], acc[mt][1]); sp[mt].y = cvt_pk_bf16(acc[mt][2], acc[mt][3]);
@@ -1117,22 +1140,27 @@
     for (int k = 0; k < 32; ++k) { *(unsigned*)(UG + (size_t)k * UGLD) = cvt_pk_bf16(l[k].x + cr, l[k].y + ci); const float nr = ar * cr - ai * ci, ni = ar * ci + ai * cr; cr = nr; ci = ni; }
     asm volatile("s_waitcnt lgkmcnt(0)" ::: "memory"); __builtin_amdgcn_s_barrier(); asm volatile("" ::: "memory");
 }
-struct OutY { bf16x8 yq[2], yw[2]; u32x2 gv[4]; float bon; };
+struct OutY { bf16x8 yq[2], yw[2]; u32x4 gr[2]; float bon; };
 __device__ __forceinline__ void rwkv_out_loady(Frame& F, int unit, int at, OutY& Lq) {
     const int lane = F.lane, fr = lane & 15, fq = lane >> 4;
     const int bh = unit >> 6, c = unit & 63, b = bh >> 3, h = bh & 7;
-    const bf16_t* QRT = (const bf16_t*)(F.ws + WS_QRT) + (size_t)unit * 4096; const bf16_t* WYT = (const bf16_t*)(F.ws + WS_WYT) + (size_t)unit * 4096;
+    const bf16_t* QRT = (const bf16_t*)(F.dout + DO_QRT) + (size_t)unit * 4096; const bf16_t* WYT = (const bf16_t*)(F.ws + WS_WYT) + (size_t)unit * 4096;
 #pragma unroll
     for (int s = 0; s < 2; ++s) { Lq.yq[s] = __builtin_nontemporal_load((const bf16x8*)(QRT + (size_t)((at * 2 + s) * 64 + lane) * 8)); Lq.yw[s] = __builtin_nontemporal_load((const bf16x8*)(WYT + (size_t)((at * 2 + s) * 64 + lane) * 8)); }
     const int tl = c * 64 + 16 * at + fr, tg = b * SEQ + tl;
-    const bf16_t* gb = (const bf16_t*)(F.ws + WS_GBUF) + (size_t)tg * RW + h * 64;
-    Lq.bon = ((const float*)(F.ws + WS_BONUS))[(size_t)tg * 8 + h];
-#pragma unroll
-    for (int bt = 0; bt < 4; ++bt) { const int i0 = 16 * bt + 4 * fq; Lq.gv[bt] = *(const u32x2*)(gb + i0); }
+    Lq.bon = ((const float*)(F.ws + WS_BONUS))[(size_t)unit * 64 + 16 * at + fr];
+#pragma unroll
+    for (int k = 0; k < 2; ++k) Lq.gr[k] = __builtin_nontemporal_load((const u32x4*)((const bf16_t*)(F.ws + WS_GBUF) + (size_t)(b * SEQ + c * 64 + 16 * at + (lane >> 3) + 8 * k) * RW + h * 64 + (lane & 7) * 8));
 }
 __device__ __forceinline__ void rwkv_out_comp(Frame& F, int unit, int at, const bf16x8 (&xs)[2][4], const bf16x8 (&xv)[2][4], const OutY& Lq) {
     const int lane = F.lane, fr = lane & 15, fq = lane >> 4;
     const int bh = unit >> 6, c = unit & 63, b = bh >> 3, h = bh & 7;
+    LAS unsigned char* YL = F.lds + F.wave * 4096;
+#pragma unroll
+    for (int k = 0; k < 2; ++k) *(LAS u32x4*)(YL + (((lane >> 3) + 8 * k) * 72 + (lane & 7) * 8) * 2) = Lq.gr[k];
+    u32x2 gvv[4];
+#pragma unroll
+    for (int bt = 0; bt < 4; ++bt) gvv[bt] = *(LAS const u32x2*)(YL + (fr * 72 + 16 * bt + 4 * fq) * 2);
     f32x4 lw[4], lb[4];
 #pragma unroll
     for (int bt = 0; bt < 4; ++bt) { const int i0 = 16 * bt + 4 * fq; lw[bt] = *(const f32x4*)(F.in[I_LNW] + h * 64 + i0); lb[bt] = *(const f32x4*)(F.in[I_LNB] + h * 64 + i0); }
@@ -1163,15 +1191,20 @@
     s2 += __shfl_xor(s2, 16); s2 += __shfl_xor(s2, 32);
     const float rstd = __builtin_amdgcn_rsqf(s2 * (1.f / 64.f) + 64e-5f);
     const int tl = c * 64 + 16 * at + fr, tg = b * SEQ + tl;
-    bf16_t* YRS = (bf16_t*)(F.dout + DO_YRS) + (size_t)tg * D + h * 64;
 #pragma unroll
     for (int bt = 0; bt < 4; ++bt) { const int i0 = 16 * bt + 4 * fq;
-        const u32x2 gv = Lq.gv[bt];
+        const u32x2 gv = gvv[bt];
         const float gg[4] = {bf_lo(gv.x), bf_hi(gv.x), bf_lo(gv.y), bf_hi(gv.y)};
         float o[4];
 #pragma unroll
         for (int e = 0; e < 4; ++e) o[e] = ((acc[bt][e] - mean) * rstd * lw[bt][e] + lb[bt][e] + bv4[bt][e]) * gg[e];
-        u32x2 w; w.x = cvt_pk_bf16(o[0], o[1]); w.y = cvt_pk_bf16(o[2], o[3]); *(u32x2*)(YRS + i0) = w; }
+        u32x2 w; w.x = cvt_pk_bf16(o[0], o[1]); w.y = cvt_pk_bf16(o[2], o[3]); *(LAS u32x2*)(YL + (fr * 72 + i0) * 2) = w; }
+    bf16_t* YRS = (bf16_t*)(F.dout + DO_YRS) + ((size_t)(b * SEQ + c * 64 + 16 * at)) * D + h * 64;
+#pragma unroll
+    for (int k = 0; k < 2; ++k) { const int row = (lane >> 3) + 8 * k, ch = lane & 7;
+        const u32x4 w = *(LAS const u32x4*)(YL + (row * 72 + ch * 8) * 2);
+        *(u32x4*)(YRS + (size_t)row * D + ch * 8) = w; }
+    asm volatile("s_waitcnt lgkmcnt(0)" ::: "memory");
 }
 __device__ __forceinline__ void rwkv_out_units(Frame& F) {
     const int lane = F.lane, fr = lane & 15, fq = lane >> 4;
@@ -1193,19 +1226,24 @@
 __device__ __forceinline__ void p8_rows(Frame& F) {
     const int gw = F.vcu * NWAVES + F.wave, NGW = F.G * NWAVES, lane = F.lane;
     const bf16_t* MX = (const bf16_t*)(F.ws + WS_MIXED); const float* ST = (const float*)(F.ws + WS_STAT1); bf16_t* H2 = (bf16_t*)(F.ws + WS_H2); float* X1 = (float*)F.dout;
+    const rsrc_t h2rc = mk_rsrc(H2);
+    const bf16_t* XNB = (const bf16_t*)(F.ws + WS_XN); const float* R0 = (const float*)(F.ws + WS_R0);
     f32x4 gp[4];
 #pragma unroll
     for (int j = 0; j < 4; ++j) gp[j] = *(const f32x4*)(F.in[I_NMPOST] + 256 * j + 4 * lane);
     for (int m0 = gw; m0 < T; m0 += 2 * NGW) {
         int mm[2] = {m0, (m0 + NGW < T) ? m0 + NGW : m0};
-        f32x4 xv[2][4]; u32x2 mw[2][4]; float st[2];
-#pragma unroll
-        for (int q = 0; q < 2; ++q) { st[q] = (lane < 16) ? ST[(size_t)mm[q] * 16 + lane] : 0.f;
-#pragma unroll
-            for (int j = 0; j < 4; ++j) { const int col = 256 * j + 4 * lane; xv[q][j] = __builtin_nontemporal_load((const f32x4*)(F.in[I_X] + (size_t)mm[q] * D + col)); mw[q][j] = __builtin_nontemporal_load((const u32x2*)(MX + (size_t)mm[q] * D + col)); } }
+        u32x2 xw[2][4], mw[2][4]; float st[2], i0[2];
+#pragma unroll
+        for (int q = 0; q < 2; ++q) { st[q] = (lane < 16) ? ST[(size_t)mm[q] * 16 + lane] : 0.f; i0[q] = R0[mm[q]];
+#pragma unroll
+            for (int j = 0; j < 4; ++j) { const int col = 256 * j + 4 * lane; xw[q][j] = __builtin_nontemporal_load((const u32x2*)(XNB + (size_t)mm[q] * D + col)); mw[q][j] = *(const u32x2*)(MX + (size_t)mm[q] * D + col); } }
 #pragma unroll
         for (int q = 0; q < 2; ++q) {
             const float rstd1 = __builtin_amdgcn_rsqf(wave_sum(st[q]) * (1.f / D) + 1e-6f);
+            f32x4 xv[2][4];
+#pragma unroll
+            for (int j = 0; j < 4; ++j) { xv[q][j].x = bf_lo(xw[q][j].x) * i0[q]; xv[q][j].y = bf_hi(xw[q][j].x) * i0[q]; xv[q][j].z = bf_lo(xw[q][j].y) * i0[q]; xv[q][j].w = bf_hi(xw[q][j].y) * i0[q]; }
             f32x4 v[4]; float s = 0.f;
 #pragma unroll
             for (int j = 0; j < 4; ++j) { const int col = 256 * j + 4 * lane;
@@ -1213,33 +1251,33 @@
                 s += (v[j].x * v[j].x + v[j].y * v[j].y) + (v[j].z * v[j].z + v[j].w * v[j].w);
                 }
             const float rstd2 = __builtin_amdgcn_rsqf(wave_sum(s) * (1.f / D) + 1e-6f);
-#pragma unroll
-            for (int j = 0; j < 4; ++j) { u32x2 w; w.x = cvt_pk_bf16(v[j].x * rstd2, v[j].y * rstd2); w.y = cvt_pk_bf16(v[j].z * rstd2, v[j].w * rstd2); *(u32x2*)(H2 + (size_t)mm[q] * D + 256 * j + 4 * lane) = w; }
+            if (lane == 0) ((float*)(F.ws + WS_R2))[mm[q]] = __builtin_amdgcn_rcpf(rstd2);
+#pragma unroll
+            for (int j = 0; j < 4; ++j) { u32x2 w; w.x = cvt_pk_bf16(v[j].x * rstd2, v[j].y * rstd2); w.y = cvt_pk_bf16(v[j].z * rstd2, v[j].w * rstd2); st8_wt(h2rc, (unsigned)((mm[q] * D + 256 * j + 4 * lane) * 2), w); }
         }
     }
 }
 __device__ __forceinline__ void p12_rows(Frame& F) {
     const int gw = F.vcu * NWAVES + F.wave, NGW = F.G * NWAVES, lane = F.lane;
-    const bf16_t* FB = (const bf16_t*)(F.ws + WS_F); const bf16_t* MX = (const bf16_t*)(F.ws + WS_MIXED);
-    const float* ST1 = (const float*)(F.ws + WS_STAT1); const float* ST2 = (const float*)(F.ws + WS_STAT2); float* OUT = (float*)F.dout;
-    f32x4 gp[4], gq[4];
-#pragma unroll
-    for (int j = 0; j < 4; ++j) { gp[j] = *(const f32x4*)(F.in[I_NMPOST] + 256 * j + 4 * lane); gq[j] = *(const f32x4*)(F.in[I_NFPOST] + 256 * j + 4 * lane); }
+    const bf16_t* FB = (const bf16_t*)(F.ws + WS_F); const bf16_t* HB = (const bf16_t*)(F.ws + WS_H2);
+    const float* R2 = (const float*)(F.ws + WS_R2); const float* ST2 = (const float*)(F.ws + WS_STAT2); float* OUT = (float*)F.dout;
+    f32x4 gq[4];
+#pragma unroll
+    for (int j = 0; j < 4; ++j) gq[j] = *(const f32x4*)(F.in[I_NFPOST] + 256 * j + 4 * lane);
     for (int m0 = gw; m0 < T; m0 += 2 * NGW) {
         int mm[2] = {m0, (m0 + NGW < T) ? m0 + NGW : m0};
-        f32x4 xv[2][4]; u32x2 mw[2][4], fw[2][4]; float s1[2], s2[2];
-#pragma unroll
-        for (int q = 0; q < 2; ++q) { s1[q] = (lane < 16) ? ST1[(size_t)mm[q] * 16 + lane] : 0.f; s2[q] = (lane < 16) ? ST2[(size_t)mm[q] * 16 + lane] : 0.f;
-#pragma unroll
-            for (int j = 0; j < 4; ++j) { const int col = 256 * j + 4 * lane; xv[q][j] = __builtin_nontemporal_load((const f32x4*)(F.in[I_X] + (size_t)mm[q] * D + col));
-                mw[q][j] = __builtin_nontemporal_load((const u32x2*)(MX + (size_t)mm[q] * D + col)); fw[q][j] = __builtin_nontemporal_load((const u32x2*)(FB + (size_t)mm[q] * D + col)); } }
+        u32x2 hw[2][4], fw[2][4]; float s2[2], i2[2];
+#pragma unroll
+        for (int q = 0; q < 2; ++q) { s2[q] = (lane < 16) ? ST2[(size_t)mm[q] * 16 + lane] : 0.f; i2[q] = R2[mm[q]];
+#pragma unroll
+            for (int j = 0; j < 4; ++j) { const int col = 256 * j + 4 * lane; hw[q][j] = __builtin_nontemporal_load((const u32x2*)(HB + (size_t)mm[q] * D + col)); fw[q][j] = *(const u32x2*)(FB + (size_t)mm[q] * D + col); } }
 #pragma unroll
         for (int q = 0; q < 2; ++q) {
-            const float rstd1 = __builtin_amdgcn_rsqf(wave_sum(s1[q]) * (1.f / D) + 1e-6f), rstd3 = __builtin_amdgcn_rsqf(wave_sum(s2[q]) * (1.f / D) + 1e-6f);
+            const float rstd3 = __builtin_amdgcn_rsqf(wave_sum(s2[q]) * (1.f / D) + 1e-6f), inv2 = i2[q];
 #pragma unroll
             for (int j = 0; j < 4; ++j) { const int col = 256 * j + 4 * lane; f32x4 o;
-                o.x = xv[q][j].x + bf_lo(mw[q][j].x) * rstd1 * gp[j].x; o.y = xv[q][j].y + bf_hi(mw[q][j].x) * rstd1 * gp[j].y; o.z = xv[q][j].z + bf_lo(mw[q][j].y) * rstd1 * gp[j].z; o.w = xv[q][j].w + bf_hi(mw[q][j].y) * rstd1 * gp[j].w;
-                o.x += bf_lo(fw[q][j].x) * rstd3 * gq[j].x; o.y += bf_hi(fw[q][j].x) * rstd3 * gq[j].y; o.z += bf_lo(fw[q][j].y) * rstd3 * gq[j].z; o.w += bf_hi(fw[q][j].y) * rstd3 * gq[j].w;
+                o.x = bf_lo(hw[q][j].x) * inv2 + bf_lo(fw[q][j].x) * rstd3 * gq[j].x; o.y = bf_hi(hw[q][j].x) * inv2 + bf_hi(fw[q][j].x) * rstd3 * gq[j].y;
+                o.z = bf_lo(hw[q][j].y) * inv2 + bf_lo(fw[q][j].y) * rstd3 * gq[j].z; o.w = bf_hi(hw[q][j].y) * inv2 + bf_hi(fw[q][j].y) * rstd3 * gq[j].w;
                 __builtin_nontemporal_store(o, (f32x4*)(OUT + (size_t)mm[q] * D + col)); }
         }
     }
@@ -1314,20 +1352,21 @@
     PH(3) if (IN(3)) {
         for (int gb = F.vcu; gb < S5G * NB; gb += F.G) {
             pg8::Gemm g{256, UGLD, 256, 0}; S5One S{WSB(WS_UG), WSB(WS_B1A), 256, gb}; EpiSlocLds E{(LAS float*)F.lds, 0};
-            pg8::gemm_phase<EpiSlocLds, S5One, true>(F.lds, g, S, E, F.tid);
+            int tA = F.tid; asm volatile("" : "+v"(tA));
+            pg8::gemm_phase<EpiSlocLds, S5One, true>(F.lds, g, S, E, tA);
             asm volatile("s_waitcnt lgkmcnt(0)" ::: "memory"); __builtin_amdgcn_s_barrier(); asm volatile("" ::: "memory");
-            s5_scan_block(F, gb); }
+            s5_scan_block(F, gb);
+            asm volatile("s_waitcnt vmcnt(0)" ::: "memory"); __builtin_amdgcn_s_barrier(); asm volatile("" ::: "memory");
+            { pg8::Gemm g2{384, UGLD, 384, 0}; S5One S2{WSB(WS_UG), WSB(WS_B1B), 384, gb}; pg8::EpiGen8<FS5Out> E2{FS5Out{WSB(WS_YSP)}, 0};
+              int tB = F.tid; asm volatile("" : "+v"(tB));
+              pg8::gemm_phase<pg8::EpiGen8<FS5Out>, S5One, true>(F.lds, g2, S2, E2, tB); } }
         for (int it = F.vcu; it < NB * NHEAD * 4; it += F.G) rwkv_scan_block(F, it);
     }
     SEAM(3);
     PH(4) if (IN(4)) {
         rwkv_out_units(F);
         VM_WAIT(); __syncthreads();
-        pg8::Gemm g{384, UGLD, 384, 0}; S5Order S{WSB(WS_UG), WSB(WS_B1B), 384, F.G, bx};
-        pg8::EpiGen8<FS5Out> E{FS5Out{WSB(WS_YSP)}, 0};
-        pg8::gemm_phase<pg8::EpiGen8<FS5Out>, S5Order, true>(F.lds, g, S, E, F.tid);
-    }
-    SEAM(4);
+    }
     PH(5) if (IN(5)) {
         pg8::Gemm g{RW, RW, RW, 1}; pg8::StaticOrder S; S.init(WSB(WS_YSP), WSB(WS_WGLU), RW, RW, T, RW, F.G, bx); S.tstepA = (size_t)16 * 256 * 2;
         EpiGlu E{WSB(WS_YSP), (bf16_t*)(F.dout + DO_YRS), F.in[I_BGLU], 0};
```

After: 1.286 ms. 1.07x faster.
